# Optimization experiments

Hardware: AMD Instinct MI355X
Metric: run time of the kernel (lower is better)

## Reference

```python
"""Two-layer interleaved hybrid decoder trunk (causal).

Layer i uses token mixer (i mod 2):
  layer 0: multi-scale causal pooling mixer (PoolFormer style, windows 2/4/8/16 over four channel groups)
  layer 1: differential attention (Diff-Transformer style) with ALiBi distance penalties
Each layer is wrapped by a macaron pair of half-step SwiGLU FFNs (Conformer style).
Every sub-layer uses DeepNorm post-normalisation: x <- LayerNorm(alpha * x + sublayer(x)).

Input  x: (BATCH, SEQ, D_MODEL) float32
Output  : (BATCH, SEQ, D_MODEL)
"""
import math
import jax, jax.numpy as jnp
from jax import lax

D_MODEL = 1024
BATCH = 8
SEQ = 8192
DEPTH = 2

N_MIXERS = 2
D_FF = 2816
FFN_RES = 0.5
POOL_WINDOWS = (2, 4, 8, 16)
POOL_GROUPS = len(POOL_WINDOWS)
POOL_GW = D_MODEL // POOL_GROUPS
N_HEADS = 8
HEAD_DIM = D_MODEL // (2 * N_HEADS)
V_DIM = 2 * HEAD_DIM
QK_W = N_HEADS * HEAD_DIM
QKV_W = 4 * QK_W + N_HEADS * V_DIM
ATTN_SCALE = HEAD_DIM ** -0.5
Q_BLOCK = 128
LN_EPS = 1e-5
RMS_EPS = 1e-5
DEEPNORM_ALPHA = (2.0 * DEPTH) ** 0.25
DEEPNORM_BETA = (8.0 * DEPTH) ** -0.25


def layer_norm(x, g, b):
    xf = x.astype(jnp.float32)
    mu = jnp.mean(xf, axis=-1, keepdims=True)
    var = jnp.mean(jnp.square(xf - mu), axis=-1, keepdims=True)
    y = (xf - mu) * lax.rsqrt(var + LN_EPS) * g.astype(jnp.float32) + b.astype(jnp.float32)
    return y.astype(x.dtype)


def deepnorm(x, y, g, b):
    return layer_norm(DEEPNORM_ALPHA * x + y, g, b)


def swiglu(x, w_in, w_out):
    gate, up = jnp.split(x @ w_in, 2, axis=-1)
    return (jax.nn.silu(gate) * up) @ w_out


def pool_mixer(x, w_pool, scale):
    """Causal multi-scale pooling: per group g, trailing mean over window w_g minus the token,
    then a per-group linear map and a per-channel scale. Cumulative-sum form."""
    B, S, D = x.shape
    xf = x.astype(jnp.float32)
    c = jnp.cumsum(xf, axis=1)
    pos = jnp.arange(S)
    outs = []
    for g, w in enumerate(POOL_WINDOWS):
        sl = slice(g * POOL_GW, (g + 1) * POOL_GW)
        cg = c[..., sl]
        shifted = jnp.pad(cg[:, :S - w], ((0, 0), (w, 0), (0, 0)))
        count = jnp.minimum(pos + 1, w).astype(jnp.float32)[None, :, None]
        d = ((cg - shifted) / count - xf[..., sl]).astype(x.dtype)
        outs.append(d @ w_pool[g])
    return jnp.concatenate(outs, axis=-1) * scale


def diff_attention(x, w_qkv, lam_q1, lam_k1, lam_q2, lam_k2, subln_g, w_o, lambda_init):
    """Causal differential attention with ALiBi on both softmax maps, swept in 128-query blocks."""
    B, S, _ = x.shape
    qkv = x @ w_qkv
    q1, q2, k1, k2, v = jnp.split(qkv, [QK_W, 2 * QK_W, 3 * QK_W, 4 * QK_W], axis=-1)

    def heads(t, d):
        return t.reshape(B, S, N_HEADS, d).transpose(0, 2, 1, 3)

    q1, q2, k1, k2 = (heads(t, HEAD_DIM) for t in (q1, q2, k1, k2))
    vf = heads(v, V_DIM).astype(jnp.float32)

    lam = (jnp.exp(jnp.sum(lam_q1.astype(jnp.float32) * lam_k1.astype(jnp.float32)))
           - jnp.exp(jnp.sum(lam_q2.astype(jnp.float32) * lam_k2.astype(jnp.float32)))
           + lambda_init)

    slopes = jnp.exp2(-8.0 * jnp.arange(1, N_HEADS + 1, dtype=jnp.float32) / N_HEADS)
    n_blocks = S // Q_BLOCK
    k_pos = jnp.arange(S)

    def to_blocks(t):
        return t.reshape(B, N_HEADS, n_blocks, Q_BLOCK, HEAD_DIM).transpose(2, 0, 1, 3, 4)

    def one_block(args):
        q1b, q2b, blk = args
        q_pos = blk * Q_BLOCK + jnp.arange(Q_BLOCK)
        dist = (q_pos[:, None] - k_pos[None, :]).astype(jnp.float32)
        causal = dist >= 0
        bias = -slopes[:, None, None] * dist

        def probs(qb, k):
            s = jnp.einsum('bhqd,bhkd->bhqk', qb, k).astype(jnp.float32) * ATTN_SCALE + bias
            return jax.nn.softmax(jnp.where(causal, s, -jnp.inf), axis=-1)

        a = probs(q1b, k1) - lam * probs(q2b, k2)
        return jnp.einsum('bhqk,bhke->bhqe', a, vf)

    o = lax.map(one_block, (to_blocks(q1), to_blocks(q2), jnp.arange(n_blocks)))
    o = o.transpose(1, 0, 3, 2, 4).reshape(B, S, N_HEADS, V_DIM)
    o = o * lax.rsqrt(jnp.mean(jnp.square(o), axis=-1, keepdims=True) + RMS_EPS)
    o = o * subln_g.astype(jnp.float32) * (1.0 - lambda_init)
    return o.reshape(B, S, N_HEADS * V_DIM).astype(x.dtype) @ w_o


def setup_inputs(seed: int = 0) -> dict:
    key = jax.random.key(seed)
    ks = iter(jax.random.split(key, 64))
    f32 = jnp.float32

    def nrm(shape, scale):
        return jax.random.normal(next(ks), shape, f32) * scale

    def gain(n):
        return 1.0 + 0.02 * jax.random.normal(next(ks), (n,), f32)

    def bias(n):
        return 0.02 * jax.random.normal(next(ks), (n,), f32)

    def ffn():
        return (nrm((D_MODEL, 2 * D_FF), D_MODEL ** -0.5),
                nrm((D_FF, D_MODEL), D_FF ** -0.5 * DEEPNORM_BETA))

    inp = {"x": jax.random.normal(next(ks), (BATCH, SEQ, D_MODEL), f32)}
    inp["l0_ffn1_w_in"], inp["l0_ffn1_w_out"] = ffn()
    inp["l0_ln1_g"], inp["l0_ln1_b"] = gain(D_MODEL), bias(D_MODEL)
    inp["l0_pool_w"] = nrm((POOL_GROUPS, POOL_GW, POOL_GW), POOL_GW ** -0.5 * DEEPNORM_BETA)
    inp["l0_pool_scale"] = gain(D_MODEL)
    inp["l0_ln2_g"], inp["l0_ln2_b"] = gain(D_MODEL), bias(D_MODEL)
    inp["l0_ffn2_w_in"], inp["l0_ffn2_w_out"] = ffn()
    inp["l0_ln3_g"], inp["l0_ln3_b"] = gain(D_MODEL), bias(D_MODEL)
    inp["l1_ffn1_w_in"], inp["l1_ffn1_w_out"] = ffn()
    inp["l1_ln1_g"], inp["l1_ln1_b"] = gain(D_MODEL), bias(D_MODEL)
    inp["l1_w_qkv"] = nrm((D_MODEL, QKV_W), D_MODEL ** -0.5)
    inp["l1_lam_q1"] = nrm((HEAD_DIM,), 0.1)
    inp["l1_lam_k1"] = nrm((HEAD_DIM,), 0.1)
    inp["l1_lam_q2"] = nrm((HEAD_DIM,), 0.1)
    inp["l1_lam_k2"] = nrm((HEAD_DIM,), 0.1)
    inp["l1_subln_g"] = gain(V_DIM)
    inp["l1_w_o"] = nrm((N_HEADS * V_DIM, D_MODEL), (N_HEADS * V_DIM) ** -0.5 * DEEPNORM_BETA)
    inp["l1_ln2_g"], inp["l1_ln2_b"] = gain(D_MODEL), bias(D_MODEL)
    inp["l1_ffn2_w_in"], inp["l1_ffn2_w_out"] = ffn()
    inp["l1_ln3_g"], inp["l1_ln3_b"] = gain(D_MODEL), bias(D_MODEL)
    return inp


def reference(x,
              l0_ffn1_w_in, l0_ffn1_w_out, l0_ln1_g, l0_ln1_b,
              l0_pool_w, l0_pool_scale, l0_ln2_g, l0_ln2_b,
              l0_ffn2_w_in, l0_ffn2_w_out, l0_ln3_g, l0_ln3_b,
              l1_ffn1_w_in, l1_ffn1_w_out, l1_ln1_g, l1_ln1_b,
              l1_w_qkv, l1_lam_q1, l1_lam_k1, l1_lam_q2, l1_lam_k2, l1_subln_g, l1_w_o,
              l1_ln2_g, l1_ln2_b,
              l1_ffn2_w_in, l1_ffn2_w_out, l1_ln3_g, l1_ln3_b):
    layers = [
        dict(ffn1=(l0_ffn1_w_in, l0_ffn1_w_out), ln1=(l0_ln1_g, l0_ln1_b),
             mix=(l0_pool_w, l0_pool_scale), ln2=(l0_ln2_g, l0_ln2_b),
             ffn2=(l0_ffn2_w_in, l0_ffn2_w_out), ln3=(l0_ln3_g, l0_ln3_b)),
        dict(ffn1=(l1_ffn1_w_in, l1_ffn1_w_out), ln1=(l1_ln1_g, l1_ln1_b),
             mix=(l1_w_qkv, l1_lam_q1, l1_lam_k1, l1_lam_q2, l1_lam_k2, l1_subln_g, l1_w_o),
             ln2=(l1_ln2_g, l1_ln2_b),
             ffn2=(l1_ffn2_w_in, l1_ffn2_w_out), ln3=(l1_ln3_g, l1_ln3_b)),
    ]
    for i in range(DEPTH):
        p = layers[i]
        x = deepnorm(x, FFN_RES * swiglu(x, *p["ffn1"]), *p["ln1"])
        if i % N_MIXERS == 0:
            y = pool_mixer(x, *p["mix"])
        else:
            lambda_init = 0.8 - 0.6 * math.exp(-0.3 * i)
            y = diff_attention(x, *p["mix"], lambda_init)
        x = deepnorm(x, y, *p["ln2"])
        x = deepnorm(x, FFN_RES * swiglu(x, *p["ffn2"]), *p["ln3"])
    return x
```

## Files before the change

### kernel.hip

```cpp
#include <hip/hip_runtime.h>
#include <hip/hip_cooperative_groups.h>
#include <cstdio>
#include <cstdint>
namespace cg = cooperative_groups;
namespace pg8 {
#define PG8_LAS __attribute__((address_space(3)))
typedef unsigned short bf16_t;
typedef short bf16x8 __attribute__((ext_vector_type(8)));
typedef float f32x4 __attribute__((ext_vector_type(4)));
typedef unsigned u32x4 __attribute__((ext_vector_type(4)));
constexpr int BM = 256, BK = 64, HALF = 128, HTB = HALF * BK * 2  , STAGE_BYTES = 8 * HTB, NXCD = 8, WGM = 8;

__host__ __device__ __forceinline__ int lds_byte(int r, int c) { const int st = (r >> 4) * 2 + (c >> 5), rr = r & 15, cc = c & 31, ob = rr * 64 + cc * 2; return st * 1024 + (ob ^ (((ob >> 9) & 1) << 5)); }
__host__ __device__ __forceinline__ void stage_rc(int b, int& R, int& C) { const int st = b / 1024, sb = b % 1024, swz = sb ^ (((sb >> 9) & 1) << 5); R = (st >> 1) * 16 + swz / 64; C = (st & 1) * 32 + (swz % 64) / 2; }
__host__ __device__ __forceinline__ int perm32(int rho) { const int n = rho >> 4, i = rho & 15; return 8 * (i >> 2) + 4 * n + (i & 3); }

struct Unit { int pm, pn; };
struct Gemm { const bf16_t* A; const bf16_t* Bt; int M, N, K, lda, ldb, apn; };

struct StaticOrder {
    int nM, nN, nwg, G, c, rev;
    __host__ __device__ void init(int M, int N, int G_, int c_, int rev_ = 0) { nM = M / BM; nN = N / BM; nwg = nM * nN; G = G_; c = c_; rev = rev_; }
    __host__ __device__ bool next(int i, Unit& u) const {
        const long L = (long)i * G + c; if (L >= nwg) return false;
        int wgid = rev ? nwg - 1 - (int)L : (int)L; { const int q = nwg / NXCD, r = nwg % NXCD, xcd = wgid % NXCD, off = wgid / NXCD; wgid = (xcd < r ? xcd * (q + 1) : r * (q + 1) + (xcd - r) * q) + off; }
        const int nig = WGM * nN, gid = wgid / nig, fm = gid * WGM, gsz = (nM - fm) < WGM ? (nM - fm) : WGM;
        u.pm = fm + ((wgid % nig) % gsz); u.pn = (wgid % nig) / gsz; return true;
    }
    __device__ __forceinline__ void a_ready(const Unit&) const {}
    __device__ __forceinline__ void done(const Unit&) const {}
};

__device__ __forceinline__ unsigned cvt_pk_bf16(float lo, float hi) { unsigned r; asm volatile("v_cvt_pk_bf16_f32 %0, %1, %2" : "=v"(r) : "v"(lo), "v"(hi)); return r; }
typedef float f32x2 __attribute__((ext_vector_type(2)));
__device__ __forceinline__ f32x2 gelu_pk(f32x2 v) {
    const f32x2 av = __builtin_elementwise_abs(v), d = av * 0.2316418882f + 1.0f;
    f32x2 t; t.x = __builtin_amdgcn_rcpf(d.x); t.y = __builtin_amdgcn_rcpf(d.y);
    f32x2 q = t * 0.5307027145f + (-0.7265760135f); q = q * t + 0.7107068705f; q = q * t + (-0.142248368f); q = q * t + 0.127414796f; q = q * t;
    const f32x2 s = (v * v) * (-0.72134752044f);
    f32x2 e; e.x = __builtin_amdgcn_exp2f(s.x); e.y = __builtin_amdgcn_exp2f(s.y);
    const f32x2 m = v * (q * e), r = v - m;
    f32x2 o; o.x = v.x < 0.f ? m.x : r.x; o.y = v.y < 0.f ? m.y : r.y; return o;
}

template <int ACT  > struct EpiBf16 {
    static constexpr bool PERM = true, AFTER_DRAIN = false; static_assert(ACT == 0 || ACT == 1, "EpiBf16: ACT is 0 (none) or 1 (gelu_pk)");
    bf16_t* O; int ldc; const float* bias; int split_cols; size_t split_stride; float scale0;
    __device__ __forceinline__ void operator()(const f32x4 (&acc)[2][2][4][2], const Unit& u, int wr, int wc, int fr, int fq) const {
        const int row0 = u.pm * BM + wr * 64 + fr; int colt = u.pn * BM; bf16_t* base = O;
        float sc = 1.f; if (split_cols) { const int t = colt / split_cols; base += (size_t)t * split_stride; colt -= t * split_cols; if (t == 0) sc = scale0; }
        const int col0 = colt + wc * 32 + 8 * fq, bcol0 = u.pn * BM + wc * 32 + 8 * fq;
        f32x4 bv[2][2];
#pragma unroll
        for (int bj = 0; bj < 2; ++bj)
#pragma unroll
            for (int n = 0; n < 2; ++n) bv[bj][n] = bias ? *(const f32x4*)(bias + bcol0 + bj * HALF + 4 * n) : (f32x4){0.f, 0.f, 0.f, 0.f};
#pragma unroll
        for (int ai = 0; ai < 2; ++ai)
#pragma unroll
            for (int m = 0; m < 4; ++m) { bf16_t* rowp = base + (size_t)(row0 + ai * HALF + m * 16) * ldc + col0;
#pragma unroll
                for (int bj = 0; bj < 2; ++bj) { f32x4 v0 = acc[ai][bj][m][0] + bv[bj][0], v1 = acc[ai][bj][m][1] + bv[bj][1];
                    if (ACT == 1) { f32x2 a = gelu_pk((f32x2){v0[0], v0[1]}), b = gelu_pk((f32x2){v0[2], v0[3]}), c = gelu_pk((f32x2){v1[0], v1[1]}), d = gelu_pk((f32x2){v1[2], v1[3]});
                        v0 = (f32x4){a.x, a.y, b.x, b.y}; v1 = (f32x4){c.x, c.y, d.x, d.y}; }
                    v0 = v0 * sc; v1 = v1 * sc; u32x4 w; w.x = cvt_pk_bf16(v0[0], v0[1]); w.y = cvt_pk_bf16(v0[2], v0[3]); w.z = cvt_pk_bf16(v1[0], v1[1]); w.w = cvt_pk_bf16(v1[2], v1[3]);
                    *(u32x4*)(rowp + bj * HALF) = w; } }
    }
};
template <class Epi, class Sched, bool ALIGN_EPI = false, bool SP2 = false>
__device__ __forceinline__ void gemm_phase(PG8_LAS unsigned char* lds, const Gemm g, const Sched& S, const Epi& E) {
    int tid_ = threadIdx.x; asm volatile("" : "+v"(tid_));
    const int tid = tid_, wid = __builtin_amdgcn_readfirstlane(tid >> 6), lane = tid & 63, wr = wid >> 2, wc = wid & 3, fr = lane & 15, fq = lane >> 4;
    const int K = g.K, nt = K / BK;
    unsigned voffA[2], voffB[2];
#pragma unroll
    for (int i = 0; i < 2; ++i) { int R, C; stage_rc(tid * 16 + i * 8192, R, C); const int Rb = Epi::PERM ? ((R & ~31) + perm32(R & 31)) : R;
        voffA[i] = (unsigned)(R * g.lda + C) * 2u; voffB[i] = (unsigned)(Rb * g.ldb + C) * 2u; }
    const size_t kstep = (size_t)(BK * 2);
    const size_t hstepA = (size_t)HALF * g.lda * 2, hstepB = (size_t)HALF * g.ldb * 2;
    const size_t tstepA = 2 * hstepA, tstepB = 2 * hstepB;
    const unsigned ldsw = (unsigned)wid * 1024u;
    const int aoff = lds_byte(wr * 64 + fr, fq * 8), boff = lds_byte(wc * 32 + fr, fq * 8);
#define PG8_SA(b, h) (((b) * 2 + (h)) * HTB)
#define PG8_SB(b, h) ((4 + (b) * 2 + (h)) * HTB)
#define PG8_STAGE(bufoff, gbase, voff) do { _Pragma("unroll") for (int _i = 0; _i < 2; ++_i) \
        __builtin_amdgcn_global_load_lds((const unsigned*)((const char*)(gbase) + (voff)[_i]), (PG8_LAS unsigned*)(lds + (bufoff) + ldsw + _i * 8192), 16, 0, 0); } while (0)
#define PG8_LDA(dst, b, h) do { _Pragma("unroll") for (int m = 0; m < 4; ++m) _Pragma("unroll") for (int k = 0; k < 2; ++k) dst[m][k] = *(const PG8_LAS bf16x8*)(lds + PG8_SA(b, h) + aoff + m * 2048 + k * 1024); } while (0)
#define PG8_LDB(dst, b, h) do { _Pragma("unroll") for (int n = 0; n < 2; ++n) _Pragma("unroll") for (int k = 0; k < 2; ++k) dst[n][k] = *(const PG8_LAS bf16x8*)(lds + PG8_SB(b, h) + boff + n * 2048 + k * 1024); } while (0)
#define PG8_MMA(ai, bj, At, Bt) do { __builtin_amdgcn_s_setprio(1); _Pragma("unroll") for (int m = 0; m < 4; ++m) _Pragma("unroll") for (int n = 0; n < 2; ++n) _Pragma("unroll") for (int k = 0; k < 2; ++k) \
        acc[ai][bj][m][n] = __builtin_amdgcn_mfma_f32_16x16x32_bf16(Bt[n][k], At[m][k], acc[ai][bj][m][n], 0, 0, 0); __builtin_amdgcn_s_setprio(0); } while (0)
#define PG8_WAIT_V(n) asm volatile("s_waitcnt vmcnt(" #n ")" ::: "memory")
#define PG8_WAIT_L(n) asm volatile("s_waitcnt lgkmcnt(" #n ")" ::: "memory")
#define PG8_BAR __builtin_amdgcn_s_barrier()
#define PG8_SCHED __builtin_amdgcn_sched_barrier(0)
    Unit cur, nxt; int ui = 0;
    if (!S.next(0, cur)) return;
    f32x4 acc[2][2][4][2];
#pragma unroll
    for (int a = 0; a < 2; ++a)
#pragma unroll
        for (int b = 0; b < 2; ++b)
#pragma unroll
            for (int m = 0; m < 4; ++m)
#pragma unroll
                for (int n = 0; n < 2; ++n) acc[a][b][m][n] = (f32x4){0.f, 0.f, 0.f, 0.f};
    bf16x8 At[4][2], B0[2][2], B1[2][2];
    const char* cA = (const char*)g.A + (size_t)cur.pm * tstepA + (size_t)cur.pn * g.apn; const char* cB = (const char*)g.Bt + (size_t)cur.pn * tstepB;
    S.a_ready(cur);
    if constexpr (SP2) {
        PG8_STAGE(PG8_SB(0, 0), cB, voffB); PG8_STAGE(PG8_SB(0, 1), cB + hstepB, voffB); PG8_STAGE(PG8_SA(0, 0), cA, voffA); PG8_STAGE(PG8_SA(0, 1), cA + hstepA, voffA);
        if (wr == 1) PG8_BAR;
        PG8_WAIT_V(2); PG8_BAR;
        PG8_STAGE(PG8_SB(1, 0), cB + kstep, voffB); PG8_STAGE(PG8_SA(1, 0), cA + kstep, voffA); PG8_STAGE(PG8_SB(1, 1), cB + hstepB + kstep, voffB);
        PG8_WAIT_V(6); PG8_BAR;
    } else {
        PG8_STAGE(PG8_SB(0, 0), cB, voffB); PG8_STAGE(PG8_SA(0, 0), cA, voffA); PG8_STAGE(PG8_SB(0, 1), cB + hstepB, voffB); PG8_STAGE(PG8_SA(0, 1), cA + hstepA, voffA);
        if (wr == 1) PG8_BAR;
        PG8_WAIT_V(4); PG8_BAR;
        PG8_STAGE(PG8_SB(1, 0), cB + kstep, voffB); PG8_STAGE(PG8_SA(1, 0), cA + kstep, voffA); PG8_STAGE(PG8_SB(1, 1), cB + hstepB + kstep, voffB);
        PG8_WAIT_V(6); PG8_BAR;
    }
    for (;;) {
        const bool has_next = S.next(ui + 1, nxt);
        const char* nA = has_next ? (const char*)g.A + (size_t)nxt.pm * tstepA + (size_t)nxt.pn * g.apn : cA; const char* nB = has_next ? (const char*)g.Bt + (size_t)nxt.pn * tstepB : cB;
        for (int t = 0; t < nt; t += 2) {
            const bool last = (t == nt - 2);
            const char* a1 = cA + (size_t)(t + 1) * kstep;
            const char* a2 = last ? nA : cA + (size_t)(t + 2) * kstep; const char* b2 = last ? nB : cB + (size_t)(t + 2) * kstep;
            const char* a3 = a2 + kstep; const char* b3 = b2 + kstep;
            if (last && has_next) S.a_ready(nxt);
            if constexpr (SP2) {
            PG8_LDB(B0, 0, 0); PG8_LDB(B1, 0, 1); PG8_SCHED; PG8_LDA(At, 0, 0); PG8_STAGE(PG8_SA(1, 1), a1 + hstepA, voffA);
            PG8_WAIT_V(8); PG8_WAIT_L(0); PG8_BAR; PG8_MMA(0, 0, At, B0); PG8_MMA(0, 1, At, B1); PG8_BAR; PG8_SCHED;
            PG8_LDA(At, 0, 1); PG8_STAGE(PG8_SB(0, 0), b2, voffB); PG8_STAGE(PG8_SB(0, 1), b2 + hstepB, voffB); PG8_STAGE(PG8_SA(0, 0), a2, voffA);
            PG8_WAIT_V(8); PG8_WAIT_L(0); PG8_BAR; PG8_MMA(1, 0, At, B0); PG8_MMA(1, 1, At, B1); PG8_BAR; PG8_SCHED;
            PG8_LDB(B0, 1, 0); PG8_LDB(B1, 1, 1); PG8_SCHED; PG8_LDA(At, 1, 0); PG8_STAGE(PG8_SA(0, 1), a2 + hstepA, voffA);
            PG8_WAIT_V(8); PG8_WAIT_L(0); PG8_BAR; PG8_MMA(0, 0, At, B0); PG8_MMA(0, 1, At, B1); PG8_BAR; PG8_SCHED;
            PG8_LDA(At, 1, 1); PG8_STAGE(PG8_SB(1, 0), b3, voffB); PG8_STAGE(PG8_SB(1, 1), b3 + hstepB, voffB); PG8_STAGE(PG8_SA(1, 0), a3, voffA);
            PG8_WAIT_V(8); PG8_WAIT_L(0); PG8_BAR; PG8_MMA(1, 0, At, B0); PG8_MMA(1, 1, At, B1); PG8_BAR; PG8_SCHED;
            } else {
            PG8_LDB(B0, 0, 0); PG8_SCHED; PG8_LDA(At, 0, 0); PG8_STAGE(PG8_SA(1, 1), a1 + hstepA, voffA);
            PG8_WAIT_L(8); PG8_BAR; PG8_WAIT_L(0); PG8_MMA(0, 0, At, B0); PG8_BAR; PG8_SCHED;
            PG8_LDB(B1, 0, 1); PG8_STAGE(PG8_SB(0, 0), b2, voffB);
            PG8_BAR; PG8_WAIT_L(0); PG8_MMA(0, 1, At, B1); PG8_BAR;
            PG8_LDA(At, 0, 1); PG8_STAGE(PG8_SA(0, 0), a2, voffA);
            PG8_BAR; PG8_WAIT_L(0); PG8_MMA(1, 0, At, B0); PG8_BAR; PG8_SCHED;
            PG8_STAGE(PG8_SB(0, 1), b2 + hstepB, voffB);
            PG8_WAIT_V(6); PG8_BAR; PG8_MMA(1, 1, At, B1); PG8_BAR;
            PG8_LDB(B0, 1, 0); PG8_SCHED; PG8_LDA(At, 1, 0); PG8_STAGE(PG8_SA(0, 1), a2 + hstepA, voffA);
            PG8_WAIT_L(8); PG8_BAR; PG8_WAIT_L(0); PG8_MMA(0, 0, At, B0); PG8_BAR; PG8_SCHED;
            PG8_LDB(B1, 1, 1); PG8_STAGE(PG8_SB(1, 0), b3, voffB);
            PG8_BAR; PG8_WAIT_L(0); PG8_MMA(0, 1, At, B1); PG8_BAR;
            PG8_LDA(At, 1, 1); PG8_STAGE(PG8_SA(1, 0), a3, voffA);
            PG8_BAR; PG8_WAIT_L(0); PG8_MMA(1, 0, At, B0); PG8_BAR; PG8_SCHED;
            PG8_STAGE(PG8_SB(1, 1), b3 + hstepB, voffB);
            PG8_WAIT_V(6); PG8_BAR; PG8_MMA(1, 1, At, B1); PG8_BAR;
            }
        }
        if constexpr (ALIGN_EPI) { if (wr == 0) PG8_BAR; }
        if constexpr (!Epi::AFTER_DRAIN) { E(acc, cur, wr, wc, fr, fq); S.done(cur); }
        if (!has_next) break;
#pragma unroll
        for (int a = 0; a < 2; ++a)
#pragma unroll
            for (int b = 0; b < 2; ++b)
#pragma unroll
                for (int m = 0; m < 4; ++m)
#pragma unroll
                    for (int n = 0; n < 2; ++n) acc[a][b][m][n] = (f32x4){0.f, 0.f, 0.f, 0.f};
        cur = nxt; cA = nA; cB = nB; ++ui;
        if constexpr (ALIGN_EPI) { if (wr == 1) PG8_BAR; }
    }
    PG8_WAIT_V(0);
    if constexpr (!ALIGN_EPI) { if (wr == 0) PG8_BAR; }
    PG8_BAR;
    if constexpr (Epi::AFTER_DRAIN) { E.fused(acc, cur, wr, wc, fr, fq, lds, wid, lane); S.done(cur); }
#undef PG8_SA
#undef PG8_SB
#undef PG8_STAGE
#undef PG8_LDA
#undef PG8_LDB
#undef PG8_MMA
#undef PG8_WAIT_V
#undef PG8_WAIT_L
#undef PG8_BAR
#undef PG8_SCHED
}
}
namespace pg8 {
struct EpiSwiglu {
    static constexpr bool PERM = true, AFTER_DRAIN = false;
    bf16_t* H; int ldh;
    __device__ __forceinline__ void operator()(const f32x4 (&acc)[2][2][4][2], const Unit& u, int wr, int wc, int fr, int fq) const {
        const int row0 = u.pm * BM + wr * 64 + fr, col0 = u.pn * HALF + wc * 32 + 8 * fq;
#pragma unroll
        for (int ai = 0; ai < 2; ++ai)
#pragma unroll
            for (int m = 0; m < 4; ++m) { bf16_t* rowp = H + (size_t)(row0 + ai * HALF + m * 16) * ldh + col0;
                float hv[8];
#pragma unroll
                for (int n = 0; n < 2; ++n)
#pragma unroll
                    for (int i = 0; i < 4; ++i) { const float g = acc[ai][0][m][n][i], up = acc[ai][1][m][n][i];
                        const float e = __builtin_amdgcn_exp2f(g * -1.4426950408889634f); hv[n * 4 + i] = g * __builtin_amdgcn_rcpf(1.0f + e) * up; }
                u32x4 w; w.x = cvt_pk_bf16(hv[0], hv[1]); w.y = cvt_pk_bf16(hv[2], hv[3]); w.z = cvt_pk_bf16(hv[4], hv[5]); w.w = cvt_pk_bf16(hv[6], hv[7]);
                *(u32x4*)rowp = w; }
    }
};
struct EpiScaleBf16 {
    static constexpr bool PERM = true, AFTER_DRAIN = false;
    bf16_t* Y; const float* cscale; float cs;
    __device__ __forceinline__ void operator()(const f32x4 (&acc)[2][2][4][2], const Unit& u, int wr, int wc, int fr, int fq) const {
        const int row0 = u.pm * BM + wr * 64 + fr, col0 = u.pn * BM + wc * 32 + 8 * fq;
        f32x4 sc[2][2];
#pragma unroll
        for (int bj = 0; bj < 2; ++bj)
#pragma unroll
            for (int n = 0; n < 2; ++n) sc[bj][n] = cscale ? *(const f32x4*)(cscale + col0 + bj * HALF + 4 * n) : (f32x4){cs, cs, cs, cs};
#pragma unroll
        for (int ai = 0; ai < 2; ++ai)
#pragma unroll
            for (int m = 0; m < 4; ++m) { bf16_t* rowp = Y + (size_t)(row0 + ai * HALF + m * 16) * 1024 + col0;
#pragma unroll
                for (int bj = 0; bj < 2; ++bj) { const f32x4 v0 = acc[ai][bj][m][0] * sc[bj][0], v1 = acc[ai][bj][m][1] * sc[bj][1];
                    u32x4 w; w.x = cvt_pk_bf16(v0[0], v0[1]); w.y = cvt_pk_bf16(v0[2], v0[3]); w.z = cvt_pk_bf16(v1[0], v1[1]); w.w = cvt_pk_bf16(v1[2], v1[3]);
                    *(u32x4*)(rowp + bj * HALF) = w; } }
    }
};
struct EpiQKV {
    static constexpr bool PERM = true, AFTER_DRAIN = false;
    bf16_t* O; float qscale; unsigned* tab;
    __device__ __forceinline__ void operator()(const f32x4 (&acc)[2][2][4][2], const Unit& u, int wr, int wc, int fr, int fq) const {
        const int row0 = u.pm * BM + wr * 64 + fr, col0 = u.pn * BM + wc * 32 + 8 * fq; const float sc = u.pn < 4 ? qscale : 1.f; const bool nrm = u.pn < 8;
        float mx[2] = {0.f, 0.f};
#pragma unroll
        for (int ai = 0; ai < 2; ++ai)
#pragma unroll
            for (int m = 0; m < 4; ++m) { bf16_t* rowp = O + (size_t)(row0 + ai * HALF + m * 16) * 3072 + col0;
#pragma unroll
                for (int bj = 0; bj < 2; ++bj) { const f32x4 v0 = acc[ai][bj][m][0] * sc, v1 = acc[ai][bj][m][1] * sc;
                    u32x4 w; w.x = cvt_pk_bf16(v0[0], v0[1]); w.y = cvt_pk_bf16(v0[2], v0[3]); w.z = cvt_pk_bf16(v1[0], v1[1]); w.w = cvt_pk_bf16(v1[2], v1[3]);
                    *(u32x4*)(rowp + bj * HALF) = w;
                    if (nrm) { const unsigned ww[4] = {w.x, w.y, w.z, w.w}; float ss = 0.f;
#pragma unroll
                        for (int k = 0; k < 4; ++k) { const float lo = __uint_as_float(ww[k] << 16), hi = __uint_as_float(ww[k] & 0xffff0000u); ss += lo * lo + hi * hi; }
                        ss += __shfl_xor(ss, 16); ss += __shfl_xor(ss, 32); mx[bj] = fmaxf(mx[bj], ss); } } }
        if (nrm) {
#pragma unroll
            for (int bj = 0; bj < 2; ++bj) { float m = mx[bj]; m = fmaxf(m, __shfl_xor(m, 1)); m = fmaxf(m, __shfl_xor(m, 2)); m = fmaxf(m, __shfl_xor(m, 4)); m = fmaxf(m, __shfl_xor(m, 8));
                if ((fr | fq) == 0) atomicMax(tab + (u.pm >> 5) * 64 + (4 * u.pn + 2 * bj + (wc >> 1)) * 2 + (wc & 1), __float_as_uint(m)); } }
    }
};
}
#define PG8_SP2 true
#define PG8_ALIGN true
#include <hip/hip_bf16.h>
#include <cmath>
#include <hip/hip_bf16.h>
#include <cmath>
namespace attn_body {
using bf16=__hip_bfloat16;
using bf16x8=__attribute__((ext_vector_type(8)))short;
using s16x4=__attribute__((ext_vector_type(4)))short;
using f32x16=__attribute__((ext_vector_type(16)))float;
using u32x4=__attribute__((ext_vector_type(4)))unsigned;
constexpr int SEQ=8192,D=64,PQ=3072,PO=2048;
constexpr int NW=8,QBLK=32,QB=QBLK*NW,KVBLK=64,NQB=SEQ/QB;
constexpr int ATTN_UNIT_ROWS=QB;
__device__ __forceinline__ int crow(int r,int hi){return (r&3)+8*(r>>2)+4*hi;}
#define SBAR() __builtin_amdgcn_sched_barrier(0)
__device__ __forceinline__ void cmask(f32x16&p0,f32x16&p1,int jb,int qrel,int hi){
  const float NEG=-INFINITY; int kb=64*jb+4*hi;
  #pragma unroll
  for(int r=0;r<16;++r){int kv=kb+(r&3)+8*(r>>2); if(kv>qrel)p0[r]=NEG; if(kv+32>qrel)p1[r]=NEG;}
}

constexpr int NSLOT=3, SLOTB=8192;
constexpr int LDS_K=0, LDS_V=NSLOT*SLOTB, LDS_WS=3*NSLOT*SLOTB, LDS_OST=LDS_WS+NW*64*4, LDS_BYTES=LDS_OST+NW*8192;
constexpr float C2=0.125f*1.4426950408889634f;
__device__ __forceinline__ void glds16(const void*gsrc,unsigned lds_dst){unsigned keep;
  asm volatile("s_mov_b32 %0, m0\n\ts_mov_b32 m0, %2\n\ts_nop 0\n\tglobal_load_lds_dwordx4 %1, off\n\ts_mov_b32 m0, %0":"=&s"(keep):"v"(gsrc),"s"(lds_dst):"memory");}
template<int IMM> __device__ __forceinline__ void glds16s(const void*sbase,unsigned voff,unsigned lds_dst){unsigned keep;
  asm volatile("s_mov_b32 %0, m0\n\ts_mov_b32 m0, %3\n\ts_nop 0\n\tglobal_load_lds_dwordx4 %1, %2 offset:%c4\n\ts_mov_b32 m0, %0":"=&s"(keep):"v"(voff),"s"(sbase),"s"(lds_dst),"i"(IMM):"memory");}
__device__ __forceinline__ float max3f(float a,float b,float c){float r;asm("v_max3_f32 %0, %1, %2, %3":"=v"(r):"v"(a),"v"(b),"v"(c));return r;}
__device__ __forceinline__ float max2f(float a,float b){float r;asm("v_max_f32_e32 %0, %1, %2":"=v"(r):"v"(a),"v"(b));return r;}
__device__ __forceinline__ float fadd_s(float a,float b){float r;asm("v_add_f32_e32 %0, %1, %2":"=v"(r):"v"(a),"v"(b));return r;}
__device__ __forceinline__ float fsub_s(float a,float b){float r;asm("v_sub_f32_e32 %0, %1, %2":"=v"(r):"v"(a),"v"(b));return r;}
typedef float f32x2_t __attribute__((ext_vector_type(2))); typedef __bf16 bf16x2_t __attribute__((ext_vector_type(2)));
__device__ __forceinline__ unsigned cvtpk_s(float lo,float hi){f32x2_t v={lo,hi};bf16x2_t b=__builtin_convertvector(v,bf16x2_t);return __builtin_bit_cast(unsigned,b);}
#define WAIT_BAR(N) asm volatile("s_waitcnt vmcnt(" #N ") lgkmcnt(0)\n\ts_barrier":::"memory")

__device__ __forceinline__ void qkt(f32x16&p0,f32x16&p1,const char*Kslot,const bf16x8*qr,const f32x16&negm,int r32,int hi){
  const char*kb=Kslot+hi*1024+r32*16;
  #pragma unroll
  for(int d0=0;d0<4;++d0){
    const bf16x8 b0=*reinterpret_cast<const bf16x8*>(kb+d0*2048);
    const bf16x8 b1=*reinterpret_cast<const bf16x8*>(kb+d0*2048+512);
    if(d0==0){p0=__builtin_amdgcn_mfma_f32_32x32x16_bf16(b0,qr[0],negm,0,0,0);p1=__builtin_amdgcn_mfma_f32_32x32x16_bf16(b1,qr[0],negm,0,0,0);}
    else{p0=__builtin_amdgcn_mfma_f32_32x32x16_bf16(b0,qr[d0],p0,0,0,0);p1=__builtin_amdgcn_mfma_f32_32x32x16_bf16(b1,qr[d0],p1,0,0,0);}}
}
typedef __attribute__((address_space(3))) const char* lds_cptr;
typedef short v4i16_t __attribute__((ext_vector_type(4)));
__device__ __forceinline__ void kload8(bf16x8*kf,lds_cptr kp){
  kf[0]=*(const __attribute__((address_space(3))) bf16x8*)(kp);      kf[1]=*(const __attribute__((address_space(3))) bf16x8*)(kp+512);
  kf[2]=*(const __attribute__((address_space(3))) bf16x8*)(kp+2048); kf[3]=*(const __attribute__((address_space(3))) bf16x8*)(kp+2560);
  kf[4]=*(const __attribute__((address_space(3))) bf16x8*)(kp+4096); kf[5]=*(const __attribute__((address_space(3))) bf16x8*)(kp+4608);
  kf[6]=*(const __attribute__((address_space(3))) bf16x8*)(kp+6144); kf[7]=*(const __attribute__((address_space(3))) bf16x8*)(kp+6656);
}
__device__ __forceinline__ void kload2(bf16x8*kf,lds_cptr kp,int j){ kf[2*j]=*(const __attribute__((address_space(3))) bf16x8*)(kp+j*2048); kf[2*j+1]=*(const __attribute__((address_space(3))) bf16x8*)(kp+j*2048+512); }
__device__ __forceinline__ s16x4 vtr(lds_cptr p){ return __builtin_bit_cast(s16x4,__builtin_amdgcn_ds_read_tr16_b64_v4i16((__attribute__((address_space(3))) v4i16_t*)p)); }
__device__ __forceinline__ float rowmax(const f32x16&p0,const f32x16&p1){
  float a=max3f(p0[0],p0[1],p1[0]),b=max3f(p0[2],p0[3],p1[1]);a=max3f(a,p1[2],p1[3]);
  #pragma unroll
  for(int r=4;r<16;r+=4){a=max3f(a,p0[r],p0[r+1]);b=max3f(b,p0[r+2],p0[r+3]);a=max3f(a,p1[r],p1[r+1]);b=max3f(b,p1[r+2],p1[r+3]);}
  const float m=max2f(a,b);
  auto rr=__builtin_amdgcn_permlane32_swap(__float_as_uint(m),__float_as_uint(m),false,false);
  return max2f(__uint_as_float(rr[0]),__uint_as_float(rr[1]));
}
__device__ __forceinline__ void pv(f32x16*o,int vb,bf16x8 pa0,bf16x8 pa1,bf16x8 pa2,bf16x8 pa3){
  #pragma unroll
  for(int d0=0;d0<4;++d0){s16x4 lo[4],hi[4];
    #pragma unroll
    for(int ks=0;ks<4;++ks){
      asm volatile("ds_read_b64_tr_b16 %0,%1 offset:%c2":"=&v"(lo[ks]):"v"(vb),"i"(d0*4096+ks*1024):"memory");
      asm volatile("ds_read_b64_tr_b16 %0,%1 offset:%c2":"=&v"(hi[ks]):"v"(vb),"i"(d0*4096+ks*1024+512):"memory");}
    asm volatile("s_waitcnt lgkmcnt(0)":::"memory");SBAR();
    #define PK(k) (bf16x8){lo[k][0],lo[k][1],lo[k][2],lo[k][3],hi[k][0],hi[k][1],hi[k][2],hi[k][3]}
    o[d0]=__builtin_amdgcn_mfma_f32_32x32x16_bf16(pa0,PK(0),o[d0],0,0,0);
    o[d0]=__builtin_amdgcn_mfma_f32_32x32x16_bf16(pa1,PK(1),o[d0],0,0,0);
    o[d0]=__builtin_amdgcn_mfma_f32_32x32x16_bf16(pa2,PK(2),o[d0],0,0,0);
    o[d0]=__builtin_amdgcn_mfma_f32_32x32x16_bf16(pa3,PK(3),o[d0],0,0,0);
    #undef PK
  }
}

#ifndef ATTN_STORE16
#define ATTN_STORE16(p,v) (*(u32x4*)(p)=(v))
#endif
template<int THRL> __device__ __forceinline__ void attn_unit(long rowbase,int qb,const bf16*Q,const bf16*__restrict__ K,const bf16*__restrict__ V,bf16*O,float sl,int T0,char*shm){
  int tid_=threadIdx.x; asm volatile("":"+v"(tid_)); const int tid=tid_,lane=tid&63,r32=lane&31,hi=lane>>5; const int wid=__builtin_amdgcn_readfirstlane(tid>>6);
  const int q0=qb*QB; const float sl64=64.f*sl, sl32=32.f*sl;
  const bf16*Qw=Q+(rowbase+q0+wid*QBLK)*PQ;
  const bf16*Kh=K+(rowbase+(long)T0*KVBLK)*PQ,*Vh=V+(rowbase+(long)T0*KVBLK)*PQ;
  const unsigned lds0=(unsigned)(uintptr_t)shm;
  float*wsf=(float*)(shm+LDS_WS)+wid*64;
  const unsigned koff=(unsigned)(lane*PQ+wid*8)*2u, voff=(unsigned)((16*(wid&3)+(lane>>2))*PQ+(wid>>2)*32+(lane&3)*8)*2u;
  const unsigned kdst=lds0+LDS_K+wid*1024, vdst=lds0+LDS_V+wid*1024;
  #define DMA_K(t,slot) glds16s<0>(Kh+(long)(t)*KVBLK*PQ,koff,(unsigned)__builtin_amdgcn_readfirstlane(kdst+(slot)))
  #define DMA_V(t,slot) do{ glds16s<0>(Vh+(long)(t)*KVBLK*PQ,voff,(unsigned)__builtin_amdgcn_readfirstlane(vdst+2*(slot))); glds16s<0>(Vh+(long)(t)*KVBLK*PQ+64,voff,(unsigned)__builtin_amdgcn_readfirstlane(vdst+2*(slot)+8192)); }while(0)
  const int vb0=(int)(lds0+LDS_V)+((lane>>4)&1)*32+(lane&3)*8+(4*hi+((lane&15)>>2))*64;
  const char*Kbase=shm+LDS_K; bf16x8 kf[8];
  const lds_cptr shm3=(lds_cptr)shm; const lds_cptr kp0=shm3+LDS_K+hi*1024+r32*16; const lds_cptr vp0=shm3+LDS_V+((lane>>4)&1)*32+(lane&3)*8+(4*hi+((lane&15)>>2))*64;
  const int NT=(q0+QB)/KVBLK-T0;
  DMA_K(0,0);DMA_V(0,0);DMA_K(1,SLOTB);
  bf16x8 qr[4];
  #pragma unroll
  for(int d0=0;d0<4;++d0)qr[d0]=*reinterpret_cast<const bf16x8*>(&Qw[(long)r32*PQ+d0*16+hi*8]);
  typedef __attribute__((address_space(3))) bf16x8* lds_q8; const lds_q8 qpark=(lds_q8)((__attribute__((address_space(3))) char*)shm+LDS_OST+wid*8192+lane*16);
  #pragma unroll
  for(int d0=0;d0<4;++d0)qpark[d0*64]=qr[d0];
  #define QLD(d0) (qpark[(d0)*64])
  float mhat=0.f,l_reg=0.f;f32x16 o[4];o[0]=f32x16{};o[1]=f32x16{};o[2]=f32x16{};o[3]=f32x16{};const int qrel=wid*QBLK+r32;
  f32x16 negm;
  #pragma unroll
  for(int r=0;r<16;++r)negm[r]=sl*(float)(T0*KVBLK+crow(r,hi)-(q0+qrel));
  asm volatile("":"+v"(negm));
  #define CMASK(P0,P1,t) do{int jb_=(t)-(NT-4); if(jb_>=0)cmask(P0,P1,jb_,qrel,hi);}while(0)
  bool resc=false;
  #define START(P0,P1) do{ const float rm=rowmax(P0,P1); resc=false; \
    { const float dl=rm; mhat=fadd_s(mhat,dl); \
      _Pragma("unroll") for(int r=0;r<16;++r){P0[r]=fsub_s(P0[r],dl);P1[r]=fsub_s(P1[r],dl);} \
      { const float adj_=sl64-dl; _Pragma("unroll") for(int r=0;r<16;++r)negm[r]+=adj_; } asm volatile("":"+v"(negm)); } \
    _Pragma("unroll") for(int r=0;r<16;++r)P0[r]=__builtin_amdgcn_exp2f(P0[r]); }while(0)
  #define RESC() do{ if(resc){ asm volatile("s_waitcnt lgkmcnt(0)":::"memory"); \
      _Pragma("unroll") for(int d_=0;d_<4;++d_) _Pragma("unroll") for(int r=0;r<16;++r)o[d_][r]*=wsf[crow(r,hi)]; } }while(0)
  f32x16 pA0,pA1,pB0,pB1;
  int sl_prev=0,sl_cur=0,sl_next=SLOTB;
  #define ROT() do{sl_prev=sl_cur;sl_cur=sl_next;sl_next=(sl_next==(NSLOT-1)*SLOTB)?0:sl_next+SLOTB;}while(0)
  DMA_K(2,2*SLOTB);
  WAIT_BAR(3);
  qkt(pA0,pA1,Kbase,qr,negm,r32,hi);asm volatile("s_nop 15\n\ts_nop 7":"+v"(pA0),"+v"(pA1));
  _Pragma("unroll") for(int r=0;r<16;++r)pA1[r]+=sl32;
  CMASK(pA0,pA1,0);
  START(pA0,pA1);
  _Pragma("unroll") for(int r=0;r<16;++r)pA1[r]=__builtin_amdgcn_exp2f(pA1[r]);
  WAIT_BAR(0);
  DMA_K(3,0);DMA_V(1,SLOTB);
  ROT();
  kload8(kf,kp0+sl_cur);
  WAIT_BAR(3);
  s16x4 vlo[8],vhi[8]; u32x4 pw0,pw1,pw2,pw3;
  #define PKW(P,B) cvtpk_s(P[B],P[B+1])
  #define PAF(k) __builtin_bit_cast(bf16x8,pw##k)
  #define VFR(i) (bf16x8){vlo[i][0],vlo[i][1],vlo[i][2],vlo[i][3],vhi[i][0],vhi[i][1],vhi[i][2],vhi[i][3]}
  #define PIN(x) asm volatile("":"+v"(x))
  #define MX3(a,b,c) __builtin_fmaxf(__builtin_fmaxf((a),(b)),(c))
  #define GAPA(MF,A0,A1,A2,A3,W0,W1,PW) do{ MF; sacc+=A0; sacc+=A1; sacc+=A2; sacc+=A3; PIN(sacc); W0; W1; PIN(PW); SBAR(); }while(0)
  #define EX(v) __builtin_amdgcn_exp2f(v)
  #define GAPB2(MF,X,B) do{ MF; X[B]=EX(X[B]); X[B+1]=EX(X[B+1]); PIN(X); SBAR(); }while(0)
  #define VRD(i) do{ vlo[i]=vtr(vp_+(((i)>>2)*4096+((i)&3)*1024)); vhi[i]=vtr(vp_+(((i)>>2)*4096+((i)&3)*1024+512)); }while(0)
  #define VRD2(i) do{ vlo[i]=vtr(vp_+((2+((i)>>2))*4096+((i)&3)*1024)); vhi[i]=vtr(vp_+((2+((i)>>2))*4096+((i)&3)*1024+512)); }while(0)
  #define KRD(G,j) do{ if(G){ kload2(kf,kp0+sl_next,j); SBAR(); } }while(0)
  #define STEP(C0,C1,P0,P1,t,GK,GV,GL) do{ SBAR(); \
    const lds_cptr vp_=vp0+2*sl_prev; \
    const bf16x8 q0_=QLD(0),q1_=QLD(1); \
    VRD(0); SBAR(); float sacc=(P0[0]+P0[1]); \
    GAPA(C0=__builtin_amdgcn_mfma_f32_32x32x16_bf16(kf[0],q0_,negm,0,0,0), P0[2],P0[3],P0[4],P0[5],     pw0[0]=PKW(P0,0), pw0[1]=PKW(P0,2), pw0); \
    VRD(4); SBAR(); GAPA(C1=__builtin_amdgcn_mfma_f32_32x32x16_bf16(kf[1],q0_,negm,0,0,0), P0[6],P0[7],P0[8],P0[9],     pw0[2]=PKW(P0,4), pw0[3]=PKW(P0,6), pw0); \
    const bf16x8 q2_=QLD(2); VRD(1); SBAR(); GAPA(C0=__builtin_amdgcn_mfma_f32_32x32x16_bf16(kf[2],q1_,C0,0,0,0),   P0[10],P0[11],P0[12],P0[13], pw1[0]=PKW(P0,8), pw1[1]=PKW(P0,10), pw1); \
    VRD(5); SBAR(); GAPA(C1=__builtin_amdgcn_mfma_f32_32x32x16_bf16(kf[3],q1_,C1,0,0,0),   P0[14],P0[15],P1[0],P1[1],   pw1[2]=PKW(P0,12),pw1[3]=PKW(P0,14), pw1); \
    const bf16x8 q3_=QLD(3); VRD(2); SBAR(); GAPA(C0=__builtin_amdgcn_mfma_f32_32x32x16_bf16(kf[4],q2_,C0,0,0,0),   P1[2],P1[3],P1[4],P1[5],     pw2[0]=PKW(P1,0), pw2[1]=PKW(P1,2), pw2); \
    VRD(6); SBAR(); GAPA(C1=__builtin_amdgcn_mfma_f32_32x32x16_bf16(kf[5],q2_,C1,0,0,0),   P1[6],P1[7],P1[8],P1[9],     pw2[2]=PKW(P1,4), pw2[3]=PKW(P1,6), pw2); \
    VRD(3); SBAR(); GAPA(C0=__builtin_amdgcn_mfma_f32_32x32x16_bf16(kf[6],q3_,C0,0,0,0),   P1[10],P1[11],P1[12],P1[13], pw3[0]=PKW(P1,8), pw3[1]=PKW(P1,10), pw3); \
    VRD(7); SBAR(); GAPA(C1=__builtin_amdgcn_mfma_f32_32x32x16_bf16(kf[7],q3_,C1,0,0,0),   P1[14],P1[15],0.f,0.f,       pw3[2]=PKW(P1,12),pw3[3]=PKW(P1,14), pw3); \
    l_reg+=sacc; \
    if(GK){DMA_K((t)+3,sl_cur);} if(GV){DMA_V((t)+1,sl_next);} \
    _Pragma("unroll") for(int r=0;r<16;++r)C1[r]+=sl32; \
    CMASK(C0,C1,t); \
    { float a=MX3(C0[0],C0[1],C1[0]),b=MX3(C0[2],C0[3],C1[1]); a=MX3(a,C1[2],C1[3]); \
      _Pragma("unroll") for(int r=4;r<16;r+=4){a=MX3(a,C0[r],C0[r+1]);b=MX3(b,C0[r+2],C0[r+3]);a=MX3(a,C1[r],C1[r+1]);b=MX3(b,C1[r+2],C1[r+3]);} \
      float rm=__builtin_fmaxf(a,b); { auto rr=__builtin_amdgcn_permlane32_swap(__float_as_uint(rm),__float_as_uint(rm),false,false); rm=__builtin_fmaxf(__uint_as_float(rr[0]),__uint_as_float(rr[1])); } \
      resc=false; float adj_=sl64; \
      if(__builtin_expect(__any(rm>(float)THRL),0)){ const float dl=__builtin_fmaxf(rm,0.f); mhat+=dl; adj_-=dl; \
        _Pragma("unroll") for(int r=0;r<16;++r){C0[r]-=dl;C1[r]-=dl;} \
        const float f=__builtin_amdgcn_exp2f(-dl); l_reg*=f; if(hi==0)wsf[r32]=f; resc=true; } \
      _Pragma("unroll") for(int r=0;r<16;++r)negm[r]+=adj_; asm volatile("":"+v"(negm)); } \
    SBAR(); \
    GAPB2(o[0]=__builtin_amdgcn_mfma_f32_32x32x16_bf16(PAF(0),VFR(0),o[0],0,0,0), C0,0); VRD2(0); SBAR(); \
    GAPB2(o[1]=__builtin_amdgcn_mfma_f32_32x32x16_bf16(PAF(0),VFR(4),o[1],0,0,0), C0,2); VRD2(4); SBAR(); \
    KRD(GL,0); GAPB2(o[0]=__builtin_amdgcn_mfma_f32_32x32x16_bf16(PAF(1),VFR(1),o[0],0,0,0), C0,4); VRD2(1); SBAR(); \
    KRD(GL,1); GAPB2(o[1]=__builtin_amdgcn_mfma_f32_32x32x16_bf16(PAF(1),VFR(5),o[1],0,0,0), C0,6); VRD2(5); SBAR(); \
    KRD(GL,2); GAPB2(o[0]=__builtin_amdgcn_mfma_f32_32x32x16_bf16(PAF(2),VFR(2),o[0],0,0,0), C0,8); VRD2(2); SBAR(); \
    KRD(GL,3); GAPB2(o[1]=__builtin_amdgcn_mfma_f32_32x32x16_bf16(PAF(2),VFR(6),o[1],0,0,0), C0,10); VRD2(6); SBAR(); \
    GAPB2(o[0]=__builtin_amdgcn_mfma_f32_32x32x16_bf16(PAF(3),VFR(3),o[0],0,0,0), C0,12); VRD2(3); SBAR(); \
    GAPB2(o[1]=__builtin_amdgcn_mfma_f32_32x32x16_bf16(PAF(3),VFR(7),o[1],0,0,0), C0,14); VRD2(7); SBAR(); \
    GAPB2(o[2]=__builtin_amdgcn_mfma_f32_32x32x16_bf16(PAF(0),VFR(0),o[2],0,0,0), C1,0); \
    GAPB2(o[3]=__builtin_amdgcn_mfma_f32_32x32x16_bf16(PAF(0),VFR(4),o[3],0,0,0), C1,2); \
    GAPB2(o[2]=__builtin_amdgcn_mfma_f32_32x32x16_bf16(PAF(1),VFR(1),o[2],0,0,0), C1,4); \
    GAPB2(o[3]=__builtin_amdgcn_mfma_f32_32x32x16_bf16(PAF(1),VFR(5),o[3],0,0,0), C1,6); \
    GAPB2(o[2]=__builtin_amdgcn_mfma_f32_32x32x16_bf16(PAF(2),VFR(2),o[2],0,0,0), C1,8); \
    GAPB2(o[3]=__builtin_amdgcn_mfma_f32_32x32x16_bf16(PAF(2),VFR(6),o[3],0,0,0), C1,10); \
    GAPB2(o[2]=__builtin_amdgcn_mfma_f32_32x32x16_bf16(PAF(3),VFR(3),o[2],0,0,0), C1,12); \
    GAPB2(o[3]=__builtin_amdgcn_mfma_f32_32x32x16_bf16(PAF(3),VFR(7),o[3],0,0,0), C1,14); \
    }while(0)
  int t=1;
  #undef CMASK
  #define CMASK(P0,P1,t) do{}while(0)
  for(;t+5<NT;t+=2){
    STEP(pB0,pB1,pA0,pA1,t,true,true,true);     WAIT_BAR(3); RESC(); ROT();
    STEP(pA0,pA1,pB0,pB1,t+1,true,true,true);   WAIT_BAR(3); RESC(); ROT();
  }
  #undef CMASK
  #define CMASK(P0,P1,t) do{int jb_=(t)-(NT-4); if(jb_>=0)cmask(P0,P1,jb_,qrel,hi);}while(0)
  #define ENDW(tt) do{ if((tt)+3<NT){WAIT_BAR(3);} else if((tt)+2<NT){WAIT_BAR(2);} else {WAIT_BAR(0);} }while(0)
  for(;t+1<NT;t+=2){
    STEP(pB0,pB1,pA0,pA1,t,(t+3<NT),(t+1<NT),(t+1<NT));       ENDW(t);   RESC(); ROT();
    STEP(pA0,pA1,pB0,pB1,t+1,(t+4<NT),(t+2<NT),(t+2<NT));     ENDW(t+1); RESC(); ROT();
  }
  STEP(pB0,pB1,pA0,pA1,NT-1,false,false,false); RESC();
  { float sacc=pB0[0]+pB0[1]; _Pragma("unroll") for(int r=2;r<16;++r)sacc+=pB0[r]; _Pragma("unroll") for(int r=0;r<16;++r)sacc+=pB1[r]; l_reg+=sacc;
    pw0=(u32x4){PKW(pB0,0),PKW(pB0,2),PKW(pB0,4),PKW(pB0,6)};pw1=(u32x4){PKW(pB0,8),PKW(pB0,10),PKW(pB0,12),PKW(pB0,14)};pw2=(u32x4){PKW(pB1,0),PKW(pB1,2),PKW(pB1,4),PKW(pB1,6)};pw3=(u32x4){PKW(pB1,8),PKW(pB1,10),PKW(pB1,12),PKW(pB1,14)};
    SBAR(); pv(o,vb0+2*sl_cur,PAF(0),PAF(1),PAF(2),PAF(3)); }
  #undef PKW
  #undef PAF
  #undef VFR
  #undef PIN
  #undef MX3
  #undef GAPA
  #undef GAPB2
  #undef VRD2
  #undef EX
  #undef VRD
  #undef KRD
  #undef STEP
  #undef ENDW
  {auto rr=__builtin_amdgcn_permlane32_swap(__float_as_uint(l_reg),__float_as_uint(l_reg),false,false);l_reg=__uint_as_float(rr[0])+__uint_as_float(rr[1]);}
  if(hi==0)wsf[32+r32]=l_reg;asm volatile("s_waitcnt lgkmcnt(0)":::"memory");
  float rli[16];
  #pragma unroll
  for(int r=0;r<16;++r)rli[r]=__builtin_amdgcn_rcpf(wsf[32+crow(r,hi)]);
  bf16*Ow=O+(rowbase+q0+wid*QBLK)*PO;
  { bf16*stg=(bf16*)(shm+LDS_OST)+wid*4096;
    #pragma unroll
    for(int r=0;r<16;++r){const int orow=crow(r,hi);
      #pragma unroll
      for(int d0=0;d0<4;++d0)stg[orow*128+d0*32+r32]=__float2bfloat16(o[d0][r]*rli[r]);}
    asm volatile("s_waitcnt lgkmcnt(0)":::"memory");
    #pragma unroll
    for(int i=0;i<8;++i){const int row=i*4+(lane>>4),ch=lane&15; const u32x4 v=*(const u32x4*)(stg+row*128+ch*8); ATTN_STORE16(Ow+(long)row*PO+ch*8,v);} }
  asm volatile("s_waitcnt lgkmcnt(0)\n\ts_barrier":::"memory");
  #undef QLD
  #undef DMA_K
  #undef DMA_V
  #undef CMASK
  #undef START
  #undef RESC
  #undef ROT
}
constexpr int ATTN_LDS_BYTES=LDS_BYTES;
template<int THRL=8> __device__ __forceinline__ void attn_phase(char*lds,const bf16*QKV,bf16*OP,unsigned*ctl){
  volatile __attribute__((address_space(3))) unsigned* qword=(volatile __attribute__((address_space(3))) unsigned*)(__attribute__((address_space(3))) char*)lds+(140*1024/4);
  const int x0=(int)(__builtin_amdgcn_s_getreg((3<<11)|20)&7u);
  for(int qi=0;qi<8;++qi){ const int b=(x0+qi)&7;
  for(;;){
    if(threadIdx.x==0){ const unsigned i=__hip_atomic_fetch_add(ctl+256+16*b,1u,__ATOMIC_RELAXED,__HIP_MEMORY_SCOPE_AGENT); *qword=i; }
    asm volatile("s_waitcnt lgkmcnt(0)\n\ts_barrier":::"memory");
    const int idx=__builtin_amdgcn_readfirstlane((int)*qword);
    asm volatile("s_waitcnt lgkmcnt(0)\n\ts_barrier":::"memory");
    if(idx>=16*NQB)break;
    const int grp=idx>>5,h=7-(grp>>1),mp=grp&1,qb=NQB-1-(idx&31);
    const float sl=__builtin_ldexpf(1.4426950408889634f,-(h+1));
    const unsigned*tq=ctl+1024+b*64+(mp*8+h)*2,*tk=tq+32;
    const float qn2=__uint_as_float(__hip_atomic_load(tq,__ATOMIC_RELAXED,__HIP_MEMORY_SCOPE_AGENT))+__uint_as_float(__hip_atomic_load(tq+1,__ATOMIC_RELAXED,__HIP_MEMORY_SCOPE_AGENT)),kn2=__uint_as_float(__hip_atomic_load(tk,__ATOMIC_RELAXED,__HIP_MEMORY_SCOPE_AGENT))+__uint_as_float(__hip_atomic_load(tk+1,__ATOMIC_RELAXED,__HIP_MEMORY_SCOPE_AGENT));
    const float thr=2.04f*sqrtf(qn2*kn2)+152.f, xs=(float)(qb*QB-63)-thr/sl;
    int T0=0; if(xs>=0.f){ T0=((int)(xs*(1.f/64.f))+1)&~1; if(T0>4*qb)T0=4*qb; }
    T0=__builtin_amdgcn_readfirstlane(T0);
    attn_unit<THRL>((long)b*SEQ,qb,QKV+mp*512+h*64,QKV+1024+mp*512+h*64,QKV+2048+h*128,OP+mp*1024+h*128,sl,T0,lds);
  } }
}
#undef SBAR
#undef WAIT_BAR
}
constexpr int NWAVES = 8;
constexpr int BATCH = 8, SEQL = 8192, DMODEL = 1024, DFF = 2816, NQKV = 3072;
constexpr int MROWS = BATCH * SEQL;
constexpr float LN_EPS = 1e-5f, RMS_EPS = 1e-5f;
constexpr float DN_ALPHA = 1.41421356237309515f;
constexpr float LAMBDA_INIT = 0.35550906759096927f;
constexpr size_t MiB = 1u << 20;
constexpr size_t WS_WIN = 2 * MiB, WIN_BYTES = 11 * MiB;
constexpr size_t WS_WOUT = 46 * MiB, WOUT_BYTES = 11 * MiB / 2;
constexpr size_t WS_WQKV = 68 * MiB, WS_WO = 74 * MiB, WS_PW = 76 * MiB;
constexpr size_t WS_Z = 80 * MiB;
constexpr size_t WS_XB = 336 * MiB;
constexpr size_t WS_H = 464 * MiB;
constexpr size_t WS_XL = 848 * MiB;
constexpr size_t WS_END = 912 * MiB;
constexpr int LDS_BYTES = 147456;
#define GAS __attribute__((address_space(1)))
#define LAS __attribute__((address_space(3)))
typedef unsigned short bf16;
typedef unsigned v4u __attribute__((ext_vector_type(4)));
typedef unsigned v2u __attribute__((ext_vector_type(2)));
typedef float f32x4 __attribute__((ext_vector_type(4)));
#define LDS_WAIT() asm volatile("s_waitcnt lgkmcnt(0)" ::: "memory")
__device__ __forceinline__ unsigned pk2(float lo, float hi) { return pg8::cvt_pk_bf16(lo, hi); }
__device__ __forceinline__ float wave_sum(float v) {
#pragma unroll
    for (int o = 1; o < 64; o <<= 1) v += __shfl_xor(v, o);
    return v;
}
__device__ __forceinline__ void p0_transpose_item(const float* W, int K, int N, bf16* WT, int mode, int row_off, LAS float* scr, int item, int lane) {
    const int nblk = N / 32, kb = item / nblk, nb = item % nblk, k0 = 64 * kb, n0 = 32 * nb;
    int r0 = row_off + n0;
    if (mode == 1) { const int j = n0 < DFF ? n0 : n0 - DFF; r0 = (j >> 7) * 256 + (j & 127) + (n0 < DFF ? 0 : 128); }
#pragma unroll 8
    for (int i = 0; i < 32; ++i) { const int kk = 2 * i + (lane >> 5); scr[kk * 33 + (lane & 31)] = W[(size_t)(k0 + kk) * N + n0 + (lane & 31)]; }
    LDS_WAIT(); asm volatile("" ::: "memory");
    const int c = lane & 7;
#pragma unroll
    for (int j = 0; j < 4; ++j) { const int n = (lane >> 3) + 8 * j; const LAS float* s = scr + (8 * c) * 33 + n;
        v4u o; o.x = pk2(s[0 * 33], s[1 * 33]); o.y = pk2(s[2 * 33], s[3 * 33]); o.z = pk2(s[4 * 33], s[5 * 33]); o.w = pk2(s[6 * 33], s[7 * 33]);
        *(GAS v4u*)(WT + (size_t)(r0 + n) * K + k0 + 8 * c) = o; }
    LDS_WAIT(); asm volatile("" ::: "memory");
}
struct Args { const float* in[30]; float* out; unsigned char* ws; };

__device__ __forceinline__ void prologue(const Args& a, LAS unsigned char* lds, int gw, int NGW, int wave, int lane) {
    LAS float* scr = (LAS float*)(lds + wave * 16384);
    unsigned char* ws = a.ws;
    constexpr int I_IN = (DMODEL / 64) * (2 * DFF / 32), I_OUT = (DFF / 64) * (DMODEL / 32), I_QKV = (DMODEL / 64) * (NQKV / 32), I_O = (DMODEL / 64) * (DMODEL / 32), I_P = (256 / 64) * (256 / 32);
    constexpr int NITEMS = 4 * I_IN + 4 * I_OUT + I_QKV + I_O + 4 * I_P;
    for (int it = gw; it < NITEMS; it += NGW) {
        int r = it;
        if (r < 4 * I_IN) { const int f = r / I_IN; const int idx = f == 0 ? 1 : f == 1 ? 9 : f == 2 ? 13 : 26;
            p0_transpose_item(a.in[idx], DMODEL, 2 * DFF, (bf16*)(ws + WS_WIN + f * WIN_BYTES), 1, 0, scr, r % I_IN, lane); continue; } r -= 4 * I_IN;
        if (r < 4 * I_OUT) { const int f = r / I_OUT; const int idx = f == 0 ? 2 : f == 1 ? 10 : f == 2 ? 14 : 27;
            p0_transpose_item(a.in[idx], DFF, DMODEL, (bf16*)(ws + WS_WOUT + f * WOUT_BYTES), 0, 0, scr, r % I_OUT, lane); continue; } r -= 4 * I_OUT;
        if (r < I_QKV) { p0_transpose_item(a.in[17], DMODEL, NQKV, (bf16*)(ws + WS_WQKV), 0, 0, scr, r, lane); continue; } r -= I_QKV;
        if (r < I_O) { p0_transpose_item(a.in[23], DMODEL, DMODEL, (bf16*)(ws + WS_WO), 0, 0, scr, r, lane); continue; } r -= I_O;
        { const int g = r / I_P; p0_transpose_item(a.in[5] + (size_t)g * 65536, 256, 256, (bf16*)(ws + WS_PW), 0, g * 256, scr, r % I_P, lane); }
    }
    const GAS f32x4* x4 = (const GAS f32x4*)a.in[0]; GAS v4u* xb = (GAS v4u*)(ws + WS_XB);
    const size_t n8 = (size_t)MROWS * DMODEL / 8, nthr = (size_t)NGW * 64;
#pragma unroll 4
    for (size_t i = (size_t)gw * 64 + lane; i < n8; i += nthr) { const f32x4 p = x4[2 * i], q = x4[2 * i + 1];
        v4u o; o.x = pk2(p.x, p.y); o.y = pk2(p.z, p.w); o.z = pk2(q.x, q.y); o.w = pk2(q.z, q.w); xb[i] = o; }
}
template <int R, bool IN_F32, bool OUT_F32> __device__ __forceinline__ void ln_pass(const float* xin, const bf16* Y, const float* g, const float* b, float* xout, bf16* XB, unsigned char* XL, int gw, int NGW, int lane) {
    f32x4 gv[4], bv[4];
#pragma unroll
    for (int j = 0; j < 4; ++j) { const int c4 = (j >> 1) * 128 + lane * 2 + (j & 1); gv[j] = ((const GAS f32x4*)g)[c4]; bv[j] = ((const GAS f32x4*)b)[c4]; }
    for (int m0 = gw * R; m0 < MROWS; m0 += NGW * R) {
        f32x4 v[R][4]; v4u yy[R][2]; float s[R], s2[R];
        if (IN_F32) {
#pragma unroll
            for (int r = 0; r < R; ++r) { const GAS f32x4* xr = (const GAS f32x4*)(xin + (size_t)(m0 + r) * DMODEL) + lane * 2; const GAS v4u* yr = (const GAS v4u*)(Y + (size_t)(m0 + r) * DMODEL) + lane;
                v[r][0] = xr[0]; v[r][1] = xr[1]; v[r][2] = xr[128]; v[r][3] = xr[129]; yy[r][0] = yr[0]; yy[r][1] = yr[64]; }
        } else {
            v4u hh[R][2]; v2u ll[R][2];
#pragma unroll
            for (int r = 0; r < R; ++r) { const GAS v4u* hr = (const GAS v4u*)(XB + (size_t)(m0 + r) * DMODEL) + lane; const GAS v2u* lr = (const GAS v2u*)(XL + (size_t)(m0 + r) * DMODEL) + lane; const GAS v4u* yr = (const GAS v4u*)(Y + (size_t)(m0 + r) * DMODEL) + lane;
                hh[r][0] = hr[0]; hh[r][1] = hr[64]; ll[r][0] = lr[0]; ll[r][1] = lr[64]; yy[r][0] = yr[0]; yy[r][1] = yr[64]; }
#pragma unroll
            for (int r = 0; r < R; ++r)
#pragma unroll
                for (int h = 0; h < 2; ++h) { const unsigned hw[4] = {hh[r][h].x, hh[r][h].y, hh[r][h].z, hh[r][h].w}; const int lw[2] = {(int)ll[r][h].x, (int)ll[r][h].y};
#pragma unroll
                    for (int q = 0; q < 2; ++q) { const float c = 1.0f / 512.0f;
                        v[r][2 * h + q] = (f32x4){__uint_as_float(hw[2 * q] << 16) + __builtin_amdgcn_cvt_f32_fp8(lw[q], 0) * c, __uint_as_float(hw[2 * q] & 0xffff0000u) + __builtin_amdgcn_cvt_f32_fp8(lw[q], 1) * c,
                                                  __uint_as_float(hw[2 * q + 1] << 16) + __builtin_amdgcn_cvt_f32_fp8(lw[q], 2) * c, __uint_as_float(hw[2 * q + 1] & 0xffff0000u) + __builtin_amdgcn_cvt_f32_fp8(lw[q], 3) * c}; } }
        }
#pragma unroll
        for (int r = 0; r < R; ++r) { const unsigned yw[8] = {yy[r][0].x, yy[r][0].y, yy[r][0].z, yy[r][0].w, yy[r][1].x, yy[r][1].y, yy[r][1].z, yy[r][1].w}; s[r] = 0.f;
#pragma unroll
            for (int j = 0; j < 4; ++j) { const f32x4 yv = (f32x4){__uint_as_float(yw[2 * j] << 16), __uint_as_float(yw[2 * j] & 0xffff0000u), __uint_as_float(yw[2 * j + 1] << 16), __uint_as_float(yw[2 * j + 1] & 0xffff0000u)};
                v[r][j] = v[r][j] * DN_ALPHA + yv; s[r] += (v[r][j].x + v[r][j].y) + (v[r][j].z + v[r][j].w); } }
#pragma unroll
        for (int o = 1; o < 64; o <<= 1)
#pragma unroll
            for (int r = 0; r < R; ++r) s[r] += __shfl_xor(s[r], o);
#pragma unroll
        for (int r = 0; r < R; ++r) { const float mean = s[r] * (1.f / DMODEL); s2[r] = 0.f;
#pragma unroll
            for (int j = 0; j < 4; ++j) { v[r][j] = v[r][j] - mean; s2[r] += (v[r][j].x * v[r][j].x + v[r][j].y * v[r][j].y) + (v[r][j].z * v[r][j].z + v[r][j].w * v[r][j].w); } }
#pragma unroll
        for (int o = 1; o < 64; o <<= 1)
#pragma unroll
            for (int r = 0; r < R; ++r) s2[r] += __shfl_xor(s2[r], o);
#pragma unroll
        for (int r = 0; r < R; ++r) { const float rstd = 1.f / sqrtf(s2[r] * (1.f / DMODEL) + LN_EPS);
#pragma unroll
            for (int j = 0; j < 4; ++j) v[r][j] = v[r][j] * rstd * gv[j] + bv[j];
            if (OUT_F32) { GAS f32x4* xo = (GAS f32x4*)(xout + (size_t)(m0 + r) * DMODEL) + lane * 2; xo[0] = v[r][0]; xo[1] = v[r][1]; xo[128] = v[r][2]; xo[129] = v[r][3]; }
            else { GAS v4u* o8 = (GAS v4u*)(XB + (size_t)(m0 + r) * DMODEL) + lane; GAS v2u* l8 = (GAS v2u*)(XL + (size_t)(m0 + r) * DMODEL) + lane;
#pragma unroll
                for (int h = 0; h < 2; ++h) { unsigned hw[4]; int lw[2];
#pragma unroll
                    for (int q = 0; q < 2; ++q) { const f32x4 x = v[r][2 * h + q]; hw[2 * q] = pk2(x.x, x.y); hw[2 * q + 1] = pk2(x.z, x.w);
                        const float l0 = (x.x - __uint_as_float(hw[2 * q] << 16)) * 512.f, l1 = (x.y - __uint_as_float(hw[2 * q] & 0xffff0000u)) * 512.f, l2 = (x.z - __uint_as_float(hw[2 * q + 1] << 16)) * 512.f, l3 = (x.w - __uint_as_float(hw[2 * q + 1] & 0xffff0000u)) * 512.f;
                        int p = __builtin_amdgcn_cvt_pk_fp8_f32(l0, l1, 0, false); lw[q] = __builtin_amdgcn_cvt_pk_fp8_f32(l2, l3, p, true); }
                    o8[64 * h] = (v4u){hw[0], hw[1], hw[2], hw[3]}; l8[64 * h] = (v2u){(unsigned)lw[0], (unsigned)lw[1]}; } }
        }
    }
}
__device__ __forceinline__ void ln_pool_pass(const bf16* Zp, const float* pscale, const float* g, const float* b, bf16* XB, unsigned char* XL, int gw, int NGW, int lane) {
    f32x4 gv[4], bv[4], pv[4];
#pragma unroll
    for (int j = 0; j < 4; ++j) { const int c4 = (j >> 1) * 128 + lane * 2 + (j & 1); gv[j] = ((const GAS f32x4*)g)[c4]; bv[j] = ((const GAS f32x4*)b)[c4]; pv[j] = ((const GAS f32x4*)pscale)[c4]; }
    const int wA = lane < 32 ? 2 : 4, wB = lane < 32 ? 8 : 16;
#define BF4LO(q) ((f32x4){__uint_as_float((q).x << 16), __uint_as_float((q).x & 0xffff0000u), __uint_as_float((q).y << 16), __uint_as_float((q).y & 0xffff0000u)})
#define BF4HI(q) ((f32x4){__uint_as_float((q).z << 16), __uint_as_float((q).z & 0xffff0000u), __uint_as_float((q).w << 16), __uint_as_float((q).w & 0xffff0000u)})
    for (int c = gw; c < MROWS / 32; c += NGW) {
        const int r0 = c * 32, t0 = r0 & (SEQL - 1);
        const GAS v4u* zp = (const GAS v4u*)(Zp + (size_t)r0 * DMODEL) + lane;
        f32x4 s[4] = {(f32x4){0.f, 0.f, 0.f, 0.f}, (f32x4){0.f, 0.f, 0.f, 0.f}, (f32x4){0.f, 0.f, 0.f, 0.f}, (f32x4){0.f, 0.f, 0.f, 0.f}};
        if (t0 > 0) for (int i = 1; i <= 16; ++i) { const v4u qa = zp[-(long)(i <= wA ? i : 1) * 128], qb = zp[-(long)(i <= wB ? i : 1) * 128 + 64]; const float ma = i <= wA ? 1.f : 0.f, mb = i <= wB ? 1.f : 0.f;
            s[0] += BF4LO(qa) * ma; s[1] += BF4HI(qa) * ma; s[2] += BF4LO(qb) * mb; s[3] += BF4HI(qb) * mb; }
        for (int j0 = 0; j0 < 32; j0 += 2) {
            v4u hh[2][2], zc[2][2], zo[2][2]; v2u ll[2][2]; f32x4 v[2][4]; float sm[2], s2[2];
#pragma unroll
            for (int r = 0; r < 2; ++r) { const int j = j0 + r, t = t0 + j; const size_t m = (size_t)(r0 + j);
                const GAS v4u* hr = (const GAS v4u*)(XB + m * DMODEL) + lane; const GAS v2u* lr = (const GAS v2u*)(XL + m * DMODEL) + lane;
                hh[r][0] = hr[0]; hh[r][1] = hr[64]; ll[r][0] = lr[0]; ll[r][1] = lr[64];
                zc[r][0] = zp[(long)j * 128]; zc[r][1] = zp[(long)j * 128 + 64];
                zo[r][0] = zp[(long)(t >= wA ? j - wA : j) * 128]; zo[r][1] = zp[(long)(t >= wB ? j - wB : j) * 128 + 64]; }
#pragma unroll
            for (int r = 0; r < 2; ++r) { const int t = t0 + j0 + r; const float ma = t >= wA ? 1.f : 0.f, mb = t >= wB ? 1.f : 0.f;
                const float rca = 1.0f / (float)(t + 1 < wA ? t + 1 : wA), rcb = 1.0f / (float)(t + 1 < wB ? t + 1 : wB);
                const f32x4 z0 = BF4LO(zc[r][0]), z1 = BF4HI(zc[r][0]), z2 = BF4LO(zc[r][1]), z3 = BF4HI(zc[r][1]);
                s[0] += z0 - BF4LO(zo[r][0]) * ma; s[1] += z1 - BF4HI(zo[r][0]) * ma; s[2] += z2 - BF4LO(zo[r][1]) * mb; s[3] += z3 - BF4HI(zo[r][1]) * mb;
                const f32x4 y[4] = {(s[0] * rca - z0) * pv[0], (s[1] * rca - z1) * pv[1], (s[2] * rcb - z2) * pv[2], (s[3] * rcb - z3) * pv[3]};
                sm[r] = 0.f;
#pragma unroll
                for (int h = 0; h < 2; ++h) { const unsigned hw[4] = {hh[r][h].x, hh[r][h].y, hh[r][h].z, hh[r][h].w}; const int lw[2] = {(int)ll[r][h].x, (int)ll[r][h].y};
#pragma unroll
                    for (int q = 0; q < 2; ++q) { const float cc = 1.0f / 512.0f;
                        const f32x4 x = (f32x4){__uint_as_float(hw[2 * q] << 16) + __builtin_amdgcn_cvt_f32_fp8(lw[q], 0) * cc, __uint_as_float(hw[2 * q] & 0xffff0000u) + __builtin_amdgcn_cvt_f32_fp8(lw[q], 1) * cc,
                                                 __uint_as_float(hw[2 * q + 1] << 16) + __builtin_amdgcn_cvt_f32_fp8(lw[q], 2) * cc, __uint_as_float(hw[2 * q + 1] & 0xffff0000u) + __builtin_amdgcn_cvt_f32_fp8(lw[q], 3) * cc};
                        v[r][2 * h + q] = x * DN_ALPHA + y[2 * h + q]; sm[r] += (v[r][2 * h + q].x + v[r][2 * h + q].y) + (v[r][2 * h + q].z + v[r][2 * h + q].w); } } }
#pragma unroll
            for (int o = 1; o < 64; o <<= 1)
#pragma unroll
                for (int r = 0; r < 2; ++r) sm[r] += __shfl_xor(sm[r], o);
#pragma unroll
            for (int r = 0; r < 2; ++r) { const float mean = sm[r] * (1.f / DMODEL); s2[r] = 0.f;
#pragma unroll
                for (int j = 0; j < 4; ++j) { v[r][j] = v[r][j] - mean; s2[r] += (v[r][j].x * v[r][j].x + v[r][j].y * v[r][j].y) + (v[r][j].z * v[r][j].z + v[r][j].w * v[r][j].w); } }
#pragma unroll
            for (int o = 1; o < 64; o <<= 1)
#pragma unroll
                for (int r = 0; r < 2; ++r) s2[r] += __shfl_xor(s2[r], o);
#pragma unroll
            for (int r = 0; r < 2; ++r) { const float rstd = 1.f / sqrtf(s2[r] * (1.f / DMODEL) + LN_EPS); const size_t m = (size_t)(r0 + j0 + r);
#pragma unroll
                for (int j = 0; j < 4; ++j) v[r][j] = v[r][j] * rstd * gv[j] + bv[j];
                GAS v4u* o8 = (GAS v4u*)(XB + m * DMODEL) + lane; GAS v2u* l8 = (GAS v2u*)(XL + m * DMODEL) + lane;
#pragma unroll
                for (int h = 0; h < 2; ++h) { unsigned hw[4]; int lw[2];
#pragma unroll
                    for (int q = 0; q < 2; ++q) { const f32x4 x = v[r][2 * h + q]; hw[2 * q] = pk2(x.x, x.y); hw[2 * q + 1] = pk2(x.z, x.w);
                        const float l0 = (x.x - __uint_as_float(hw[2 * q] << 16)) * 512.f, l1 = (x.y - __uint_as_float(hw[2 * q] & 0xffff0000u)) * 512.f, l2 = (x.z - __uint_as_float(hw[2 * q + 1] << 16)) * 512.f, l3 = (x.w - __uint_as_float(hw[2 * q + 1] & 0xffff0000u)) * 512.f;
                        int p = __builtin_amdgcn_cvt_pk_fp8_f32(l0, l1, 0, false); lw[q] = __builtin_amdgcn_cvt_pk_fp8_f32(l2, l3, p, true); }
                    o8[64 * h] = (v4u){hw[0], hw[1], hw[2], hw[3]}; l8[64 * h] = (v2u){(unsigned)lw[0], (unsigned)lw[1]}; } }
        }
    }
#undef BF4LO
#undef BF4HI
}
__device__ __forceinline__ void pool_diff_pass(const bf16* XB, const unsigned char* XL, bf16* DB, int gw, int NGW, int lane) {
#define XLOAD(roff) ({ const v2u h_ = hc[(long)(roff) * 256]; const int l_ = (int)lc[(long)(roff) * 256]; const float c_ = 1.0f / 512.0f; \
        (f32x4){__uint_as_float(h_.x << 16) + __builtin_amdgcn_cvt_f32_fp8(l_, 0) * c_, __uint_as_float(h_.x & 0xffff0000u) + __builtin_amdgcn_cvt_f32_fp8(l_, 1) * c_, \
                __uint_as_float(h_.y << 16) + __builtin_amdgcn_cvt_f32_fp8(l_, 2) * c_, __uint_as_float(h_.y & 0xffff0000u) + __builtin_amdgcn_cvt_f32_fp8(l_, 3) * c_}; })
    for (int it = gw; it < (MROWS / 32) * 4; it += NGW) {
        const int g = it & 3, r0 = (it >> 2) * 32, t0 = r0 & (SEQL - 1), w = 2 << g;
        const GAS v2u* hc = (const GAS v2u*)(XB + (size_t)r0 * DMODEL + g * 256) + lane;
        const GAS unsigned* lc = (const GAS unsigned*)(XL + (size_t)r0 * DMODEL + g * 256) + lane;
        GAS v2u* dc = (GAS v2u*)(DB + (size_t)r0 * DMODEL + g * 256) + lane;
        f32x4 s = (f32x4){0.f, 0.f, 0.f, 0.f};
        if (t0 > 0) for (int i = 1; i <= w; ++i) s += XLOAD(-i);
        const float rw = 1.0f / (float)w;
        for (int j0 = 0; j0 < 32; j0 += 8) { f32x4 xv[8], xo[8];
#pragma unroll
            for (int k = 0; k < 8; ++k) { const int j = j0 + k, t = t0 + j; xv[k] = XLOAD(j); xo[k] = XLOAD(t >= w ? j - w : j); }
#pragma unroll
            for (int k = 0; k < 8; ++k) { const int j = j0 + k, t = t0 + j; s += xv[k]; if (t >= w) s -= xo[k];
                const float rc = t + 1 < w ? 1.0f / (float)(t + 1) : rw;
                const f32x4 d = s * rc - xv[k]; v2u o; o.x = pk2(d.x, d.y); o.y = pk2(d.z, d.w); dc[(long)j * 256] = o; } }
    }
#undef XLOAD
}
__device__ __forceinline__ void attn_combine_pass(const bf16* OP, const float* lq1, const float* lk1, const float* lq2, const float* lk2, const float* sg, bf16* OB, int gw, int NGW, int lane) {
    const float lam = __expf(wave_sum(lq1[lane] * lk1[lane])) - __expf(wave_sum(lq2[lane] * lk2[lane])) + LAMBDA_INIT;
    float gl[16];
#pragma unroll
    for (int i = 0; i < 16; ++i) gl[i] = sg[(lane & 7) * 16 + i] * (1.0f - LAMBDA_INIT);
    for (int m0 = gw * 4; m0 < MROWS; m0 += NGW * 4) {
        v4u A0[4], A1[4], B0[4], B1[4];
#pragma unroll
        for (int r = 0; r < 4; ++r) { const GAS v4u* p1 = (const GAS v4u*)(OP + (size_t)(m0 + r) * 2048) + lane * 2; const GAS v4u* p2 = p1 + 128; A0[r] = p1[0]; A1[r] = p1[1]; B0[r] = p2[0]; B1[r] = p2[1]; }
#pragma unroll
        for (int r = 0; r < 4; ++r) { const int m = m0 + r; const v4u a0 = A0[r], a1 = A1[r], b0 = B0[r], b1 = B1[r];
        unsigned aw[8] = {a0.x, a0.y, a0.z, a0.w, a1.x, a1.y, a1.z, a1.w}, bw[8] = {b0.x, b0.y, b0.z, b0.w, b1.x, b1.y, b1.z, b1.w};
        float o[16]; float ss = 0.f;
#pragma unroll
        for (int i = 0; i < 8; ++i) { const float x0 = __uint_as_float(aw[i] << 16), x1 = __uint_as_float(aw[i] & 0xffff0000u), y0 = __uint_as_float(bw[i] << 16), y1 = __uint_as_float(bw[i] & 0xffff0000u);
            o[2 * i] = x0 - lam * y0; o[2 * i + 1] = x1 - lam * y1; ss += o[2 * i] * o[2 * i] + o[2 * i + 1] * o[2 * i + 1]; }
        ss += __shfl_xor(ss, 1); ss += __shfl_xor(ss, 2); ss += __shfl_xor(ss, 4);
        const float rs = 1.0f / sqrtf(ss * (1.0f / 128.0f) + RMS_EPS);
        v4u w0, w1;
        w0.x = pk2(o[0] * rs * gl[0], o[1] * rs * gl[1]); w0.y = pk2(o[2] * rs * gl[2], o[3] * rs * gl[3]); w0.z = pk2(o[4] * rs * gl[4], o[5] * rs * gl[5]); w0.w = pk2(o[6] * rs * gl[6], o[7] * rs * gl[7]);
        w1.x = pk2(o[8] * rs * gl[8], o[9] * rs * gl[9]); w1.y = pk2(o[10] * rs * gl[10], o[11] * rs * gl[11]); w1.z = pk2(o[12] * rs * gl[12], o[13] * rs * gl[13]); w1.w = pk2(o[14] * rs * gl[14], o[15] * rs * gl[15]);
        GAS v4u* q = (GAS v4u*)(OB + (size_t)m * DMODEL) + lane * 2; q[0] = w0; q[1] = w1; }
    }
}

#define XB_TMO      128
#define XB_XCNT(j)  (256  + 64 * (j))
#define XB_XSUB(j)  (1280 + 64 * (j))
#define XB_XGEN(j)  (2304 + 64 * (j))
#define XB_TOP      3328
#define XB_TOPGEN   3392
#define XCD_BAR_WORDS 3456
#define XB_SPIN_CAP (1u << 18)

__device__ __forceinline__ unsigned xb_ld(unsigned* p)              { return __hip_atomic_load(p, __ATOMIC_RELAXED, __HIP_MEMORY_SCOPE_AGENT); }
__device__ __forceinline__ unsigned xb_add(unsigned* p, unsigned v) { return __hip_atomic_fetch_add(p, v, __ATOMIC_RELAXED, __HIP_MEMORY_SCOPE_AGENT); }
__device__ __forceinline__ unsigned xb_xcc_id() { return (unsigned)__builtin_amdgcn_s_getreg((3 << 11) | 20) & 0xFu; }
#define XB_SPIN(cond, bar) do { unsigned _sp = 0; while (cond) { __builtin_amdgcn_s_sleep(1); \
    if ((++_sp & 255u) == 0u) { if (xb_ld(&(bar)[XB_TMO])) break; if (_sp > XB_SPIN_CAP) { atomicAdd(&(bar)[XB_TMO], 1u); break; } } } } while (0)

struct XcdBarrier {
    unsigned* bar; unsigned x;
    volatile LAS unsigned* st;
};

__device__ __forceinline__ XcdBarrier xcd_barrier_post(unsigned* bar, volatile LAS unsigned* st) {
    XcdBarrier b; b.bar = bar; b.x = xb_xcc_id(); b.st = st;
    if (threadIdx.x == 0) (void)xb_add(&bar[XB_XCNT(b.x)], 1u);
    return b;
}
__device__ __forceinline__ void xcd_barrier_complete(unsigned* bar, unsigned x, unsigned& nloc, unsigned& nx) {
    const unsigned G = gridDim.x * gridDim.y * gridDim.z;
    unsigned sum, cnt, mine, sp = 0u;
    for (;;) {
        sum = 0u; cnt = 0u; mine = 0u;
#pragma unroll
        for (unsigned j = 0; j < 16; ++j) { const unsigned c = xb_ld(&bar[XB_XCNT(j)]); sum += c; cnt += (c > 0u) ? 1u : 0u; mine = (j == x) ? c : mine; }
        if (sum == G) break;
        __builtin_amdgcn_s_sleep(1);
        if ((++sp & 255u) == 0u) { if (xb_ld(&bar[XB_TMO])) break; if (sp > XB_SPIN_CAP) { atomicAdd(&bar[XB_TMO], 1u); break; } }
    }
    nloc = mine > 0u ? mine : 1u; nx = cnt > 0u ? cnt : 1u;
}

__device__ __forceinline__ void xcd_barrier(const XcdBarrier& b) {
    asm volatile("s_waitcnt vmcnt(0)" ::: "memory");
    __syncthreads();
    if (threadIdx.x == 0) {
        unsigned* bar = b.bar;
        __builtin_amdgcn_s_waitcnt(0);
        unsigned nloc = b.st[0], nx = b.st[1];
        if (nloc == 0u) { xcd_barrier_complete(bar, b.x, nloc, nx); b.st[0] = nloc; b.st[1] = nx; }
        const unsigned old = xb_add(&bar[XB_XSUB(b.x)], 1u);
        const unsigned gen = old / nloc;
        if (old + 1u == (gen + 1u) * nloc) {
            __builtin_amdgcn_fence(__ATOMIC_RELEASE, "agent");
            asm volatile("s_waitcnt vmcnt(0)" ::: "memory");
            const unsigned og = xb_add(&bar[XB_TOP], 1u);
            const unsigned tg = og / nx;
            if (og + 1u == (tg + 1u) * nx) xb_add(&bar[XB_TOPGEN], 1u);
            else XB_SPIN(xb_ld(&bar[XB_TOPGEN]) == tg, bar);
            __builtin_amdgcn_fence(__ATOMIC_ACQUIRE, "agent");
            xb_add(&bar[XB_XGEN(b.x)], 1u);
            asm volatile("s_waitcnt vmcnt(0)" ::: "memory");
        } else {
            XB_SPIN(xb_ld(&bar[XB_XGEN(b.x)]) == gen, bar);
            __builtin_amdgcn_fence(__ATOMIC_ACQUIRE, "agent");
            asm volatile("s_waitcnt vmcnt(0)" ::: "memory");
        }
    }
    __syncthreads();
}

__device__ __forceinline__ void norm_pass(const bf16* QKV, unsigned* tab, int gw, int NGW, int lane) {
    for (int c = gw; c < MROWS / 32; c += NGW) {
        const int r0 = c * 32, b = r0 / SEQL; float mx[4] = {0.f, 0.f, 0.f, 0.f};
#pragma unroll 4
        for (int i = 0; i < 32; ++i) { const GAS v4u* p = (const GAS v4u*)(QKV + (size_t)(r0 + i) * NQKV) + lane;
#pragma unroll
            for (int j = 0; j < 4; ++j) { const v4u w = p[64 * j]; float ss = 0.f; const unsigned ww[4] = {w.x, w.y, w.z, w.w};
#pragma unroll
                for (int k = 0; k < 4; ++k) { const float lo = __uint_as_float(ww[k] << 16), hi = __uint_as_float(ww[k] & 0xffff0000u); ss += lo * lo + hi * hi; }
                ss += __shfl_xor(ss, 1); ss += __shfl_xor(ss, 2); ss += __shfl_xor(ss, 4); mx[j] = fmaxf(mx[j], ss); } }
        if ((lane & 7) == 0) {
#pragma unroll
            for (int j = 0; j < 4; ++j) atomicMax(tab + b * 32 + j * 8 + (lane >> 3), __float_as_uint(mx[j])); }
    }
}

__global__ void __launch_bounds__(NWAVES * 64, 2) mk_fwd(Args args) {
    extern __shared__ __attribute__((aligned(16))) unsigned char lds[];
    cg::grid_group grid = cg::this_grid();
    LAS unsigned char* L = (LAS unsigned char*)lds;
    const int wave = __builtin_amdgcn_readfirstlane((int)threadIdx.x >> 6);
#define lane ({ int t_ = threadIdx.x; asm volatile("" : "+v"(t_)); t_ & 63; })
    const int G = gridDim.x, bx = blockIdx.x, vcu = (G % 8 == 0) ? (bx % 8) * (G / 8) + bx / 8 : bx;
    const int gw = vcu * NWAVES + wave, NGW = G * NWAVES;
    unsigned char* ws = args.ws;
    unsigned char* XL = ws + WS_XL; bf16* Y = (bf16*)(ws + WS_Z); bf16* XB = (bf16*)(ws + WS_XB); bf16* H = (bf16*)(ws + WS_H);
#define GEMM_SWIGLU(f) do { pg8::Gemm g_{XB, (const bf16*)(ws + WS_WIN + (f) * WIN_BYTES), MROWS, 2 * DFF, DMODEL, DMODEL, DMODEL, 0}; pg8::StaticOrder S_; S_.init(MROWS, 2 * DFF, G, bx); \
        pg8::EpiSwiglu E_{H, DFF}; pg8::gemm_phase<pg8::EpiSwiglu, pg8::StaticOrder, PG8_ALIGN, PG8_SP2>(L, g_, S_, E_); } while (0)
#define GEMM_DOWN(f) do { pg8::Gemm g_{H, (const bf16*)(ws + WS_WOUT + (f) * WOUT_BYTES), MROWS, DMODEL, DFF, DFF, DFF, 0}; pg8::StaticOrder S_; S_.init(MROWS, DMODEL, G, bx, 1); \
        pg8::EpiScaleBf16 E_{Y, nullptr, 0.5f}; pg8::gemm_phase<pg8::EpiScaleBf16, pg8::StaticOrder, PG8_ALIGN, PG8_SP2>(L, g_, S_, E_); } while (0)
#define FFN(f, ig, ib, INF, OUTF) do { GEMM_SWIGLU(f); SYNC(); GEMM_DOWN(f); SYNC(); ln_pass<4, INF, OUTF>(args.in[0], Y, args.in[ig], args.in[ib], args.out, XB, XL, gw, NGW, lane); SYNC(); } while (0)

    unsigned* ctl = (unsigned*)ws;
    volatile LAS unsigned* bst = (volatile LAS unsigned*)(L + 141 * 1024);
    if (threadIdx.x < 2) bst[threadIdx.x] = 0u;
    if (bx == 0) for (int i = threadIdx.x; i < 8192; i += NWAVES * 64) ctl[i] = 0u;
    prologue(args, L, gw, NGW, wave, lane);
    __syncthreads(); grid.sync();
    const XcdBarrier xbar = xcd_barrier_post(ctl + 4096, bst);
#define SYNC() xcd_barrier(xbar)
    FFN(0, 3, 4, true, false);
    { pg8::Gemm g_{XB, (const bf16*)(ws + WS_PW), MROWS, DMODEL, 256, DMODEL, 256, 512}; pg8::StaticOrder S_; S_.init(MROWS, DMODEL, G, bx);
      pg8::EpiScaleBf16 E_{Y, nullptr, 1.0f}; pg8::gemm_phase<pg8::EpiScaleBf16, pg8::StaticOrder, PG8_ALIGN, PG8_SP2>(L, g_, S_, E_); }
    SYNC(); ln_pool_pass(Y, args.in[6], args.in[7], args.in[8], XB, XL, gw, NGW, lane); SYNC();
    FFN(1, 11, 12, false, false);
    FFN(2, 15, 16, false, false);
    { pg8::Gemm g_{XB, (const bf16*)(ws + WS_WQKV), MROWS, NQKV, DMODEL, DMODEL, DMODEL, 0}; pg8::StaticOrder S_; S_.init(MROWS, NQKV, G, bx);
      pg8::EpiQKV E_{H, attn_body::C2, ctl + 1024}; pg8::gemm_phase<pg8::EpiQKV, pg8::StaticOrder, PG8_ALIGN, PG8_SP2>(L, g_, S_, E_); }
    SYNC();
    attn_body::attn_phase<16>((char*)lds, (const attn_body::bf16*)H, (attn_body::bf16*)Y, ctl);
    SYNC();
    attn_combine_pass((const bf16*)Y, args.in[18], args.in[19], args.in[20], args.in[21], args.in[22], H, gw, NGW, lane);
    SYNC();
    { pg8::Gemm g_{H, (const bf16*)(ws + WS_WO), MROWS, DMODEL, DMODEL, DMODEL, DMODEL, 0}; pg8::StaticOrder S_; S_.init(MROWS, DMODEL, G, bx);
      pg8::EpiScaleBf16 E_{Y, nullptr, 1.0f}; pg8::gemm_phase<pg8::EpiScaleBf16, pg8::StaticOrder, PG8_ALIGN, PG8_SP2>(L, g_, S_, E_); }
    SYNC(); ln_pass<4, false, false>(nullptr, Y, args.in[24], args.in[25], nullptr, XB, XL, gw, NGW, lane); SYNC();
    FFN(3, 28, 29, false, true);
#undef lane
}

extern "C" void kernel_launch(void* const* d_in, const int* in_sizes, int n_in, void* d_out, int out_size, void* d_ws, size_t ws_size, hipStream_t stream) {
    static int grid = 0;
    if (grid == 0) {
        if (n_in != 30 || in_sizes[0] != MROWS * DMODEL || out_size != MROWS * DMODEL || ws_size < WS_END) { fprintf(stderr, "kernel_launch: unexpected shapes: n_in %d in0 %d out %d ws %zu\n", n_in, n_in > 0 ? in_sizes[0] : -1, out_size, ws_size); grid = -1; return; }
        int dev = 0, cus = 0, per_cu = 0;
        hipGetDevice(&dev); hipDeviceGetAttribute(&cus, hipDeviceAttributeMultiprocessorCount, dev);
        if (hipFuncSetAttribute((const void*)mk_fwd, hipFuncAttributeMaxDynamicSharedMemorySize, LDS_BYTES) != hipSuccess) { fprintf(stderr, "kernel_launch: hipFuncSetAttribute failed\n"); grid = -1; return; }
        if (hipOccupancyMaxActiveBlocksPerMultiprocessor(&per_cu, (const void*)mk_fwd, NWAVES * 64, LDS_BYTES) != hipSuccess || per_cu < 1) { fprintf(stderr, "kernel_launch: occupancy query says %d blocks per CU\n", per_cu); per_cu = 1; }
        (void)hipGetLastError();
        grid = cus * per_cu;
    }
    if (grid < 0) return;
    Args a{};
    for (int i = 0; i < 30; ++i) a.in[i] = (const float*)d_in[i];
    a.out = (float*)d_out; a.ws = (unsigned char*)d_ws;
    void* kargs[] = {&a};
    hipError_t e = hipLaunchCooperativeKernel((const void*)mk_fwd, dim3(grid), dim3(NWAVES * 64), kargs, LDS_BYTES, stream);
    if (e != hipSuccess) fprintf(stderr, "cooperative launch failed: %s (grid %d)\n", hipGetErrorString(e), grid);
}
```

Baseline: 6.735 ms.

## Fuse differential-attention combine and sub-RMSNorm into attention epilogue

Each attention work unit now processes both query/key maps of a head back to back. The first writes its output to a scratch buffer, and the second reads it back in its epilogue to apply the lambda-weighted difference, the RMS normalisation and the gain scaling. This removes the separate combine pass and one grid-wide barrier. Cross-lane reductions are also switched from __shfl_xor to ds_swizzle and permlane32_swap helpers. The cost is halving the number of schedulable units while making each one longer, plus an extra global round trip of the first-map output.

```diff
diff --git a/kernel.hip b/kernel.hip
--- a/kernel.hip
+++ b/kernel.hip
@@ -3,6 +3,10 @@
 #include <cstdio>
 #include <cstdint>
 namespace cg = cooperative_groups;
+template <int M> __device__ __forceinline__ float lane_xor(float v) { static_assert(M >= 1 && M <= 16, "lane_xor: within a 32-lane half"); return __uint_as_float((unsigned)__builtin_amdgcn_ds_swizzle((int)__float_as_uint(v), (M << 10) | 0x1f)); }
+__device__ __forceinline__ float half_sum(float v) { auto rr = __builtin_amdgcn_permlane32_swap(__float_as_uint(v), __float_as_uint(v), false, false); return __uint_as_float(rr[0]) + __uint_as_float(rr[1]); }
+__device__ __forceinline__ float half_max(float v) { auto rr = __builtin_amdgcn_permlane32_swap(__float_as_uint(v), __float_as_uint(v), false, false); return fmaxf(__uint_as_float(rr[0]), __uint_as_float(rr[1])); }
+__device__ __forceinline__ float wave_sum64(float v) { v += lane_xor<1>(v); v += lane_xor<2>(v); v += lane_xor<4>(v); v += lane_xor<8>(v); v += lane_xor<16>(v); return half_sum(v); }
 namespace pg8 {
 #define PG8_LAS __attribute__((address_space(3)))
 typedef unsigned short bf16_t;
@@ -244,10 +248,10 @@
                     if (nrm) { const unsigned ww[4] = {w.x, w.y, w.z, w.w}; float ss = 0.f;
 #pragma unroll
                         for (int k = 0; k < 4; ++k) { const float lo = __uint_as_float(ww[k] << 16), hi = __uint_as_float(ww[k] & 0xffff0000u); ss += lo * lo + hi * hi; }
-                        ss += __shfl_xor(ss, 16); ss += __shfl_xor(ss, 32); mx[bj] = fmaxf(mx[bj], ss); } } }
+                        ss += lane_xor<16>(ss); ss = half_sum(ss); mx[bj] = fmaxf(mx[bj], ss); } } }
         if (nrm) {
 #pragma unroll
-            for (int bj = 0; bj < 2; ++bj) { float m = mx[bj]; m = fmaxf(m, __shfl_xor(m, 1)); m = fmaxf(m, __shfl_xor(m, 2)); m = fmaxf(m, __shfl_xor(m, 4)); m = fmaxf(m, __shfl_xor(m, 8));
+            for (int bj = 0; bj < 2; ++bj) { float m = mx[bj]; m = fmaxf(m, lane_xor<1>(m)); m = fmaxf(m, lane_xor<2>(m)); m = fmaxf(m, lane_xor<4>(m)); m = fmaxf(m, lane_xor<8>(m));
                 if ((fr | fq) == 0) atomicMax(tab + (u.pm >> 5) * 64 + (4 * u.pn + 2 * bj + (wc >> 1)) * 2 + (wc & 1), __float_as_uint(m)); } }
     }
 };
@@ -264,7 +268,7 @@
 using s16x4=__attribute__((ext_vector_type(4)))short;
 using f32x16=__attribute__((ext_vector_type(16)))float;
 using u32x4=__attribute__((ext_vector_type(4)))unsigned;
-constexpr int SEQ=8192,D=64,PQ=3072,PO=2048;
+constexpr int SEQ=8192,D=64,PQ=3072,PO=1024;
 constexpr int NW=8,QBLK=32,QB=QBLK*NW,KVBLK=64,NQB=SEQ/QB;
 constexpr int ATTN_UNIT_ROWS=QB;
 __device__ __forceinline__ int crow(int r,int hi){return (r&3)+8*(r>>2)+4*hi;}
@@ -337,9 +341,9 @@
 #ifndef ATTN_STORE16
 #define ATTN_STORE16(p,v) (*(u32x4*)(p)=(v))
 #endif
-template<int THRL> __device__ __forceinline__ void attn_unit(long rowbase,int qb,const bf16*Q,const bf16*__restrict__ K,const bf16*__restrict__ V,bf16*O,float sl,int T0,char*shm){
+template<int THRL,int MODE> __device__ __forceinline__ void attn_unit(long rowbase,int qb,const bf16*Q,const bf16*__restrict__ K,const bf16*__restrict__ V,bf16*O,const bf16*O1,float lam,const float*gsc,float sl,int T0,char*shm){
   int tid_=threadIdx.x; asm volatile("":"+v"(tid_)); const int tid=tid_,lane=tid&63,r32=lane&31,hi=lane>>5; const int wid=__builtin_amdgcn_readfirstlane(tid>>6);
-  const int q0=qb*QB; const float sl64=64.f*sl, sl32=32.f*sl;
+  const int q0=qb*QB; const float sl64=__uint_as_float(__builtin_amdgcn_readfirstlane(__float_as_uint(64.f*sl))), sl32=__uint_as_float(__builtin_amdgcn_readfirstlane(__float_as_uint(32.f*sl)));
   const bf16*Qw=Q+(rowbase+q0+wid*QBLK)*PQ;
   const bf16*Kh=K+(rowbase+(long)T0*KVBLK)*PQ,*Vh=V+(rowbase+(long)T0*KVBLK)*PQ;
   const unsigned lds0=(unsigned)(uintptr_t)shm;
@@ -348,7 +352,6 @@
   const unsigned kdst=lds0+LDS_K+wid*1024, vdst=lds0+LDS_V+wid*1024;
   #define DMA_K(t,slot) glds16s<0>(Kh+(long)(t)*KVBLK*PQ,koff,(unsigned)__builtin_amdgcn_readfirstlane(kdst+(slot)))
   #define DMA_V(t,slot) do{ glds16s<0>(Vh+(long)(t)*KVBLK*PQ,voff,(unsigned)__builtin_amdgcn_readfirstlane(vdst+2*(slot))); glds16s<0>(Vh+(long)(t)*KVBLK*PQ+64,voff,(unsigned)__builtin_amdgcn_readfirstlane(vdst+2*(slot)+8192)); }while(0)
-  const int vb0=(int)(lds0+LDS_V)+((lane>>4)&1)*32+(lane&3)*8+(4*hi+((lane&15)>>2))*64;
   const char*Kbase=shm+LDS_K; bf16x8 kf[8];
   const lds_cptr shm3=(lds_cptr)shm; const lds_cptr kp0=shm3+LDS_K+hi*1024+r32*16; const lds_cptr vp0=shm3+LDS_V+((lane>>4)&1)*32+(lane&3)*8+(4*hi+((lane&15)>>2))*64;
   const int NT=(q0+QB)/KVBLK-T0;
@@ -460,7 +463,7 @@
   STEP(pB0,pB1,pA0,pA1,NT-1,false,false,false); RESC();
   { float sacc=pB0[0]+pB0[1]; _Pragma("unroll") for(int r=2;r<16;++r)sacc+=pB0[r]; _Pragma("unroll") for(int r=0;r<16;++r)sacc+=pB1[r]; l_reg+=sacc;
     pw0=(u32x4){PKW(pB0,0),PKW(pB0,2),PKW(pB0,4),PKW(pB0,6)};pw1=(u32x4){PKW(pB0,8),PKW(pB0,10),PKW(pB0,12),PKW(pB0,14)};pw2=(u32x4){PKW(pB1,0),PKW(pB1,2),PKW(pB1,4),PKW(pB1,6)};pw3=(u32x4){PKW(pB1,8),PKW(pB1,10),PKW(pB1,12),PKW(pB1,14)};
-    SBAR(); pv(o,vb0+2*sl_cur,PAF(0),PAF(1),PAF(2),PAF(3)); }
+    SBAR(); pv(o,(int)(unsigned)(uintptr_t)vp0+2*sl_cur,PAF(0),PAF(1),PAF(2),PAF(3)); }
   #undef PKW
   #undef PAF
   #undef VFR
@@ -486,8 +489,25 @@
       #pragma unroll
       for(int d0=0;d0<4;++d0)stg[orow*128+d0*32+r32]=__float2bfloat16(o[d0][r]*rli[r]);}
     asm volatile("s_waitcnt lgkmcnt(0)":::"memory");
+    if(MODE==0){
     #pragma unroll
-    for(int i=0;i<8;++i){const int row=i*4+(lane>>4),ch=lane&15; const u32x4 v=*(const u32x4*)(stg+row*128+ch*8); ATTN_STORE16(Ow+(long)row*PO+ch*8,v);} }
+    for(int i=0;i<8;++i){const int row=i*4+(lane>>4),ch=lane&15; const u32x4 v=*(const u32x4*)(stg+row*128+ch*8); ATTN_STORE16(Ow+(long)row*PO+ch*8,v);}
+    } else {
+    const int ch=lane&15; const bf16*O1w=O1+(rowbase+q0+wid*QBLK)*PO; u32x4 a1[8]; float gl[8];
+    #pragma unroll
+    for(int i=0;i<8;++i)a1[i]=*(const u32x4*)(O1w+(long)(i*4+(lane>>4))*PO+ch*8);
+    #pragma unroll
+    for(int k=0;k<8;++k)gl[k]=gsc[ch*8+k];
+    #pragma unroll
+    for(int i=0;i<8;++i){const int row=i*4+(lane>>4); const u32x4 v2=*(const u32x4*)(stg+row*128+ch*8);
+      const unsigned w1[4]={a1[i].x,a1[i].y,a1[i].z,a1[i].w},w2[4]={v2.x,v2.y,v2.z,v2.w}; float ov[8]; float ss=0.f;
+      #pragma unroll
+      for(int k=0;k<4;++k){ ov[2*k]=__uint_as_float(w1[k]<<16)-lam*__uint_as_float(w2[k]<<16); ov[2*k+1]=__uint_as_float(w1[k]&0xffff0000u)-lam*__uint_as_float(w2[k]&0xffff0000u); ss+=ov[2*k]*ov[2*k]+ov[2*k+1]*ov[2*k+1]; }
+      ss+=lane_xor<1>(ss);ss+=lane_xor<2>(ss);ss+=lane_xor<4>(ss);ss+=lane_xor<8>(ss);
+      const float rs=1.0f/sqrtf(ss*(1.0f/128.0f)+1e-5f);
+      u32x4 w; w.x=cvtpk_s(ov[0]*rs*gl[0],ov[1]*rs*gl[1]); w.y=cvtpk_s(ov[2]*rs*gl[2],ov[3]*rs*gl[3]); w.z=cvtpk_s(ov[4]*rs*gl[4],ov[5]*rs*gl[5]); w.w=cvtpk_s(ov[6]*rs*gl[6],ov[7]*rs*gl[7]);
+      ATTN_STORE16(Ow+(long)row*PO+ch*8,w);}
+    } }
   asm volatile("s_waitcnt lgkmcnt(0)\n\ts_barrier":::"memory");
   #undef QLD
   #undef DMA_K
@@ -498,24 +518,34 @@
   #undef ROT
 }
 constexpr int ATTN_LDS_BYTES=LDS_BYTES;
-template<int THRL=8> __device__ __forceinline__ void attn_phase(char*lds,const bf16*QKV,bf16*OP,unsigned*ctl){
+template<int THRL=8> __device__ __forceinline__ void attn_phase(char*lds,const bf16*QKV,bf16*O1,bf16*OB,const float*lq1,const float*lk1,const float*lq2,const float*lk2,const float*gsub,float*gsc_ws,float lambda_init,unsigned*ctl){
   volatile __attribute__((address_space(3))) unsigned* qword=(volatile __attribute__((address_space(3))) unsigned*)(__attribute__((address_space(3))) char*)lds+(140*1024/4);
   const int x0=(int)(__builtin_amdgcn_s_getreg((3<<11)|20)&7u);
+  float lam; { const int l_=threadIdx.x&63; float a=lq1[l_]*lk1[l_],c=lq2[l_]*lk2[l_];
+    a=wave_sum64(a); c=wave_sum64(c);
+    lam=__expf(a)-__expf(c)+lambda_init; lam=__uint_as_float(__builtin_amdgcn_readfirstlane(__float_as_uint(lam))); }
+  float*gsc=gsc_ws+blockIdx.x*128;
+  if(threadIdx.x<128)gsc[threadIdx.x]=gsub[threadIdx.x]*(1.0f-lambda_init);
+  asm volatile("s_waitcnt vmcnt(0)":::"memory");
   for(int qi=0;qi<8;++qi){ const int b=(x0+qi)&7;
   for(;;){
     if(threadIdx.x==0){ const unsigned i=__hip_atomic_fetch_add(ctl+256+16*b,1u,__ATOMIC_RELAXED,__HIP_MEMORY_SCOPE_AGENT); *qword=i; }
     asm volatile("s_waitcnt lgkmcnt(0)\n\ts_barrier":::"memory");
     const int idx=__builtin_amdgcn_readfirstlane((int)*qword);
     asm volatile("s_waitcnt lgkmcnt(0)\n\ts_barrier":::"memory");
-    if(idx>=16*NQB)break;
-    const int grp=idx>>5,h=7-(grp>>1),mp=grp&1,qb=NQB-1-(idx&31);
-    const float sl=__builtin_ldexpf(1.4426950408889634f,-(h+1));
-    const unsigned*tq=ctl+1024+b*64+(mp*8+h)*2,*tk=tq+32;
-    const float qn2=__uint_as_float(__hip_atomic_load(tq,__ATOMIC_RELAXED,__HIP_MEMORY_SCOPE_AGENT))+__uint_as_float(__hip_atomic_load(tq+1,__ATOMIC_RELAXED,__HIP_MEMORY_SCOPE_AGENT)),kn2=__uint_as_float(__hip_atomic_load(tk,__ATOMIC_RELAXED,__HIP_MEMORY_SCOPE_AGENT))+__uint_as_float(__hip_atomic_load(tk+1,__ATOMIC_RELAXED,__HIP_MEMORY_SCOPE_AGENT));
-    const float thr=2.04f*sqrtf(qn2*kn2)+152.f, xs=(float)(qb*QB-63)-thr/sl;
-    int T0=0; if(xs>=0.f){ T0=((int)(xs*(1.f/64.f))+1)&~1; if(T0>4*qb)T0=4*qb; }
-    T0=__builtin_amdgcn_readfirstlane(T0);
-    attn_unit<THRL>((long)b*SEQ,qb,QKV+mp*512+h*64,QKV+1024+mp*512+h*64,QKV+2048+h*128,OP+mp*1024+h*128,sl,T0,lds);
+    if(idx>=8*NQB)break;
+    const int h=7-(idx>>5),qb=NQB-1-(idx&31);
+    const float sl=__uint_as_float(__builtin_amdgcn_readfirstlane(__float_as_uint(__builtin_ldexpf(1.4426950408889634f,-(h+1)))));
+    int T0m[2];
+    #pragma unroll
+    for(int mp=0;mp<2;++mp){
+      const unsigned*tq=ctl+1024+b*64+(mp*8+h)*2,*tk=tq+32;
+      const float qn2=__uint_as_float(__hip_atomic_load(tq,__ATOMIC_RELAXED,__HIP_MEMORY_SCOPE_AGENT))+__uint_as_float(__hip_atomic_load(tq+1,__ATOMIC_RELAXED,__HIP_MEMORY_SCOPE_AGENT)),kn2=__uint_as_float(__hip_atomic_load(tk,__ATOMIC_RELAXED,__HIP_MEMORY_SCOPE_AGENT))+__uint_as_float(__hip_atomic_load(tk+1,__ATOMIC_RELAXED,__HIP_MEMORY_SCOPE_AGENT));
+      const float thr=2.04f*sqrtf(qn2*kn2)+152.f, xs=(float)(qb*QB-63)-thr/sl;
+      int T0=0; if(xs>=0.f){ T0=((int)(xs*(1.f/64.f))+1)&~1; if(T0>4*qb)T0=4*qb; }
+      T0m[mp]=__builtin_amdgcn_readfirstlane(T0); }
+    attn_unit<THRL,0>((long)b*SEQ,qb,QKV+h*64,QKV+1024+h*64,QKV+2048+h*128,O1+h*128,nullptr,0.f,nullptr,sl,T0m[0],lds);
+    attn_unit<THRL,1>((long)b*SEQ,qb,QKV+512+h*64,QKV+1536+h*64,QKV+2048+h*128,OB+h*128,O1+h*128,lam,gsc,sl,T0m[1],lds);
   } }
 }
 #undef SBAR
@@ -530,7 +560,7 @@
 constexpr size_t MiB = 1u << 20;
 constexpr size_t WS_WIN = 2 * MiB, WIN_BYTES = 11 * MiB;
 constexpr size_t WS_WOUT = 46 * MiB, WOUT_BYTES = 11 * MiB / 2;
-constexpr size_t WS_WQKV = 68 * MiB, WS_WO = 74 * MiB, WS_PW = 76 * MiB;
+constexpr size_t WS_WQKV = 68 * MiB, WS_WO = 74 * MiB, WS_PW = 76 * MiB, WS_GSC = 77 * MiB;
 constexpr size_t WS_Z = 80 * MiB;
 constexpr size_t WS_XB = 336 * MiB;
 constexpr size_t WS_H = 464 * MiB;
@@ -545,11 +575,7 @@
 typedef float f32x4 __attribute__((ext_vector_type(4)));
 #define LDS_WAIT() asm volatile("s_waitcnt lgkmcnt(0)" ::: "memory")
 __device__ __forceinline__ unsigned pk2(float lo, float hi) { return pg8::cvt_pk_bf16(lo, hi); }
-__device__ __forceinline__ float wave_sum(float v) {
-#pragma unroll
-    for (int o = 1; o < 64; o <<= 1) v += __shfl_xor(v, o);
-    return v;
-}
+__device__ __forceinline__ float wave_sum(float v) { return wave_sum64(v); }
 __device__ __forceinline__ void p0_transpose_item(const float* W, int K, int N, bf16* WT, int mode, int row_off, LAS float* scr, int item, int lane) {
     const int nblk = N / 32, kb = item / nblk, nb = item % nblk, k0 = 64 * kb, n0 = 32 * nb;
     int r0 = row_off + n0;
@@ -617,17 +643,13 @@
             for (int j = 0; j < 4; ++j) { const f32x4 yv = (f32x4){__uint_as_float(yw[2 * j] << 16), __uint_as_float(yw[2 * j] & 0xffff0000u), __uint_as_float(yw[2 * j + 1] << 16), __uint_as_float(yw[2 * j + 1] & 0xffff0000u)};
                 v[r][j] = v[r][j] * DN_ALPHA + yv; s[r] += (v[r][j].x + v[r][j].y) + (v[r][j].z + v[r][j].w); } }
 #pragma unroll
-        for (int o = 1; o < 64; o <<= 1)
-#pragma unroll
-            for (int r = 0; r < R; ++r) s[r] += __shfl_xor(s[r], o);
+        for (int r = 0; r < R; ++r) s[r] = wave_sum64(s[r]);
 #pragma unroll
         for (int r = 0; r < R; ++r) { const float mean = s[r] * (1.f / DMODEL); s2[r] = 0.f;
 #pragma unroll
             for (int j = 0; j < 4; ++j) { v[r][j] = v[r][j] - mean; s2[r] += (v[r][j].x * v[r][j].x + v[r][j].y * v[r][j].y) + (v[r][j].z * v[r][j].z + v[r][j].w * v[r][j].w); } }
 #pragma unroll
-        for (int o = 1; o < 64; o <<= 1)
-#pragma unroll
-            for (int r = 0; r < R; ++r) s2[r] += __shfl_xor(s2[r], o);
+        for (int r = 0; r < R; ++r) s2[r] = wave_sum64(s2[r]);
 #pragma unroll
         for (int r = 0; r < R; ++r) { const float rstd = 1.f / sqrtf(s2[r] * (1.f / DMODEL) + LN_EPS);
 #pragma unroll
@@ -680,17 +702,13 @@
                                                  __uint_as_float(hw[2 * q + 1] << 16) + __builtin_amdgcn_cvt_f32_fp8(lw[q], 2) * cc, __uint_as_float(hw[2 * q + 1] & 0xffff0000u) + __builtin_amdgcn_cvt_f32_fp8(lw[q], 3) * cc};
                         v[r][2 * h + q] = x * DN_ALPHA + y[2 * h + q]; sm[r] += (v[r][2 * h + q].x + v[r][2 * h + q].y) + (v[r][2 * h + q].z + v[r][2 * h + q].w); } } }
 #pragma unroll
-            for (int o = 1; o < 64; o <<= 1)
-#pragma unroll
-                for (int r = 0; r < 2; ++r) sm[r] += __shfl_xor(sm[r], o);
+            for (int r = 0; r < 2; ++r) sm[r] = wave_sum64(sm[r]);
 #pragma unroll
             for (int r = 0; r < 2; ++r) { const float mean = sm[r] * (1.f / DMODEL); s2[r] = 0.f;
 #pragma unroll
                 for (int j = 0; j < 4; ++j) { v[r][j] = v[r][j] - mean; s2[r] += (v[r][j].x * v[r][j].x + v[r][j].y * v[r][j].y) + (v[r][j].z * v[r][j].z + v[r][j].w * v[r][j].w); } }
 #pragma unroll
-            for (int o = 1; o < 64; o <<= 1)
-#pragma unroll
-                for (int r = 0; r < 2; ++r) s2[r] += __shfl_xor(s2[r], o);
+            for (int r = 0; r < 2; ++r) s2[r] = wave_sum64(s2[r]);
 #pragma unroll
             for (int r = 0; r < 2; ++r) { const float rstd = 1.f / sqrtf(s2[r] * (1.f / DMODEL) + LN_EPS); const size_t m = (size_t)(r0 + j0 + r);
 #pragma unroll
@@ -746,7 +764,7 @@
 #pragma unroll
         for (int i = 0; i < 8; ++i) { const float x0 = __uint_as_float(aw[i] << 16), x1 = __uint_as_float(aw[i] & 0xffff0000u), y0 = __uint_as_float(bw[i] << 16), y1 = __uint_as_float(bw[i] & 0xffff0000u);
             o[2 * i] = x0 - lam * y0; o[2 * i + 1] = x1 - lam * y1; ss += o[2 * i] * o[2 * i] + o[2 * i + 1] * o[2 * i + 1]; }
-        ss += __shfl_xor(ss, 1); ss += __shfl_xor(ss, 2); ss += __shfl_xor(ss, 4);
+        ss += lane_xor<1>(ss); ss += lane_xor<2>(ss); ss += lane_xor<4>(ss);
         const float rs = 1.0f / sqrtf(ss * (1.0f / 128.0f) + RMS_EPS);
         v4u w0, w1;
         w0.x = pk2(o[0] * rs * gl[0], o[1] * rs * gl[1]); w0.y = pk2(o[2] * rs * gl[2], o[3] * rs * gl[3]); w0.z = pk2(o[4] * rs * gl[4], o[5] * rs * gl[5]); w0.w = pk2(o[6] * rs * gl[6], o[7] * rs * gl[7]);
@@ -832,7 +850,7 @@
             for (int j = 0; j < 4; ++j) { const v4u w = p[64 * j]; float ss = 0.f; const unsigned ww[4] = {w.x, w.y, w.z, w.w};
 #pragma unroll
                 for (int k = 0; k < 4; ++k) { const float lo = __uint_as_float(ww[k] << 16), hi = __uint_as_float(ww[k] & 0xffff0000u); ss += lo * lo + hi * hi; }
-                ss += __shfl_xor(ss, 1); ss += __shfl_xor(ss, 2); ss += __shfl_xor(ss, 4); mx[j] = fmaxf(mx[j], ss); } }
+                ss += lane_xor<1>(ss); ss += lane_xor<2>(ss); ss += lane_xor<4>(ss); mx[j] = fmaxf(mx[j], ss); } }
         if ((lane & 7) == 0) {
 #pragma unroll
             for (int j = 0; j < 4; ++j) atomicMax(tab + b * 32 + j * 8 + (lane >> 3), __float_as_uint(mx[j])); }
@@ -872,11 +890,9 @@
     { pg8::Gemm g_{XB, (const bf16*)(ws + WS_WQKV), MROWS, NQKV, DMODEL, DMODEL, DMODEL, 0}; pg8::StaticOrder S_; S_.init(MROWS, NQKV, G, bx);
       pg8::EpiQKV E_{H, attn_body::C2, ctl + 1024}; pg8::gemm_phase<pg8::EpiQKV, pg8::StaticOrder, PG8_ALIGN, PG8_SP2>(L, g_, S_, E_); }
     SYNC();
-    attn_body::attn_phase<16>((char*)lds, (const attn_body::bf16*)H, (attn_body::bf16*)Y, ctl);
+    attn_body::attn_phase<16>((char*)lds, (const attn_body::bf16*)H, (attn_body::bf16*)Y, (attn_body::bf16*)(ws + WS_Z + 128 * MiB), args.in[18], args.in[19], args.in[20], args.in[21], args.in[22], (float*)(ws + WS_GSC), LAMBDA_INIT, ctl);
     SYNC();
-    attn_combine_pass((const bf16*)Y, args.in[18], args.in[19], args.in[20], args.in[21], args.in[22], H, gw, NGW, lane);
-    SYNC();
-    { pg8::Gemm g_{H, (const bf16*)(ws + WS_WO), MROWS, DMODEL, DMODEL, DMODEL, DMODEL, 0}; pg8::StaticOrder S_; S_.init(MROWS, DMODEL, G, bx);
+    { pg8::Gemm g_{(const bf16*)(ws + WS_Z + 128 * MiB), (const bf16*)(ws + WS_WO), MROWS, DMODEL, DMODEL, DMODEL, DMODEL, 0}; pg8::StaticOrder S_; S_.init(MROWS, DMODEL, G, bx);
       pg8::EpiScaleBf16 E_{Y, nullptr, 1.0f}; pg8::gemm_phase<pg8::EpiScaleBf16, pg8::StaticOrder, PG8_ALIGN, PG8_SP2>(L, g_, S_, E_); }
     SYNC(); ln_pass<4, false, false>(nullptr, Y, args.in[24], args.in[25], nullptr, XB, XL, gw, NGW, lane); SYNC();
     FFN(3, 28, 29, false, true);
```

Measured after the change: 6.688 ms. No clear change (-0.7%).
